# Optimization experiments

Measured on AMD Instinct MI355X. Metric: run time of the kernel, lower is better.

## Reference

```python
"""Hybrid decoder block: parallel GLA + S5 token mixers merged by per-channel sigmoid gates, then a squared-ReLU MLP, with sandwich RMSNorm and Hymba-style meta tokens.

Inputs: x (BATCH, SEQ, D_MODEL) plus parameters (stacked with a leading DEPTH axis per layer; meta tokens shared).
Output: (BATCH, SEQ, D_MODEL).
"""
import jax, jax.numpy as jnp
from jax import lax
import numpy as np

D_MODEL = 1024
BATCH = 8
SEQ = 4096
DEPTH = 1

N_META = 16
CHUNK = 64
N_PAD = CHUNK - N_META
GLA_HEADS = 4
GLA_DK = 128
GLA_DV = 256
GLA_KEY = GLA_HEADS * GLA_DK
GLA_VAL = GLA_HEADS * GLA_DV
GATE_RANK = 16
GATE_TAU = 16.0
SSM_WIDTH = D_MODEL
SSM_GROUP = 16
SSM_GROUPS = SSM_WIDTH // SSM_GROUP
SSM_STATE = 64
D_FF = 4 * D_MODEL
EPS = 1e-6

Q_END = GLA_KEY
K_END = Q_END + GLA_KEY
V_END = K_END + GLA_VAL
R_END = V_END + GLA_VAL
A_END = R_END + GATE_RANK
U_END = A_END + SSM_WIDTH
G1_END = U_END + D_MODEL
IN_WIDTH = G1_END + D_MODEL


def rmsnorm(x, g):
    xf = x.astype(jnp.float32)
    ms = jnp.mean(xf * xf, axis=-1, keepdims=True)
    return (xf * lax.rsqrt(ms + EPS) * g.astype(jnp.float32)).astype(x.dtype)


def gla_chunked(q, k, v, log_a):
    """Causal gated linear attention. q,k,log_a: (B,P,H,DK); v: (B,P,H,DV); P % CHUNK == 0.
    S_t = diag(alpha_t) S_{t-1} + k_t^T v_t ; o_t = q_t S_t."""
    bsz, p, h, dk = q.shape
    dv = v.shape[-1]
    nc = p // CHUNK

    def to_chunks(t):
        return t.reshape(bsz, nc, CHUNK, h, t.shape[-1]).transpose(1, 0, 3, 2, 4)

    qc, kc, vc = to_chunks(q), to_chunks(k), to_chunks(v)
    b = jnp.cumsum(to_chunks(log_a).astype(jnp.float32), axis=3)
    b_ref = b[:, :, :, CHUNK // 2:CHUNK // 2 + 1, :]
    q_in = qc * jnp.exp(b - b_ref)
    k_in = kc * jnp.exp(b_ref - b)
    mask = jnp.tril(jnp.ones((CHUNK, CHUNK), dtype=bool))
    scores = jnp.where(mask, jnp.einsum('nbhid,nbhjd->nbhij', q_in, k_in), 0.0)
    o_intra = jnp.einsum('nbhij,nbhjv->nbhiv', scores, vc.astype(jnp.float32))

    b_last = b[:, :, :, -1:, :]
    q_inter = qc * jnp.exp(b)
    k_state = kc * jnp.exp(b_last - b)
    decay_chunk = jnp.exp(b_last[:, :, :, 0, :])

    def step(state, inp):
        qi, ks, vv, dc = inp
        o = jnp.einsum('bhid,bhdv->bhiv', qi, state)
        new_state = dc[..., None] * state + jnp.einsum('bhjd,bhjv->bhdv', ks, vv.astype(jnp.float32))
        return new_state, o

    s0 = jnp.zeros((bsz, h, dk, dv), jnp.float32)
    _, o_inter = lax.scan(step, s0, (q_inter, k_state, vc, decay_chunk))
    o = (o_intra + o_inter).transpose(1, 0, 3, 2, 4).reshape(bsz, p, h, dv)
    return o.astype(v.dtype)


def _complex_combine(e1, e2):
    a1r, a1i, b1r, b1i = e1
    a2r, a2i, b2r, b2i = e2
    return (a2r * a1r - a2i * a1i,
            a2r * a1i + a2i * a1r,
            a2r * b1r - a2i * b1i + b2r,
            a2r * b1i + a2i * b1r + b2i)


def s5_ssm(u, a_re, a_im, log_step, b_re, b_im, c_re, c_im, d_skip):
    """Grouped complex-diagonal S5 layer, ZOH discretised. u: (B,P,SSM_WIDTH) -> (B,P,SSM_WIDTH).
    x_t = Lbar x_{t-1} + Bbar u_t ; y_t = Re(C x_t) + D u_t (per group of 16 channels)."""
    bsz, p, _ = u.shape
    g, n, hg = SSM_GROUPS, SSM_STATE, SSM_GROUP
    ar = a_re.astype(jnp.float32)
    ai = a_im.astype(jnp.float32)
    dt = jnp.exp(log_step.astype(jnp.float32))[:, None]
    mag = jnp.exp(ar * dt)
    lam_re, lam_im = mag * jnp.cos(ai * dt), mag * jnp.sin(ai * dt)
    zr, zi = lam_re - 1.0, lam_im
    den = ar * ar + ai * ai
    fr = (zr * ar + zi * ai) / den
    fi = (zi * ar - zr * ai) / den
    br, bi = b_re.astype(jnp.float32), b_im.astype(jnp.float32)
    bb_re = fr[..., None] * br - fi[..., None] * bi
    bb_im = fr[..., None] * bi + fi[..., None] * br
    cr, ci = c_re.astype(jnp.float32), c_im.astype(jnp.float32)

    nc = p // CHUNK
    uc = u.reshape(bsz, nc, CHUNK, g, hg).transpose(1, 0, 2, 3, 4)
    lam_b_re = jnp.broadcast_to(lam_re, (bsz, CHUNK, g, n))
    lam_b_im = jnp.broadcast_to(lam_im, (bsz, CHUNK, g, n))

    def step(carry, u_blk):
        h_re, h_im = carry
        uf = u_blk.astype(jnp.float32)
        bu_re = jnp.einsum('bcgh,gnh->bcgn', uf, bb_re)
        bu_im = jnp.einsum('bcgh,gnh->bcgn', uf, bb_im)
        acc_re, acc_im, x_re, x_im = lax.associative_scan(
            _complex_combine, (lam_b_re, lam_b_im, bu_re, bu_im), axis=1)
        s_re = x_re + acc_re * h_re[:, None] - acc_im * h_im[:, None]
        s_im = x_im + acc_re * h_im[:, None] + acc_im * h_re[:, None]
        y = jnp.einsum('bcgn,ghn->bcgh', s_re, cr) - jnp.einsum('bcgn,ghn->bcgh', s_im, ci)
        return (s_re[:, -1], s_im[:, -1]), y

    carry0 = (jnp.zeros((bsz, g, n), jnp.float32), jnp.zeros((bsz, g, n), jnp.float32))
    _, y = lax.scan(step, carry0, uc)
    y = y.transpose(1, 0, 2, 3, 4).reshape(bsz, p, g * hg)
    return (y + d_skip.astype(jnp.float32) * u.astype(jnp.float32)).astype(u.dtype)


def setup_inputs(seed: int = 0) -> dict:
    key = jax.random.key(seed)
    ks = jax.random.split(key, 24)
    nrm = lambda k, shape, s: jax.random.normal(k, shape, jnp.float32) * s
    gain = lambda k, shape: 1.0 + 0.05 * jax.random.normal(k, shape, jnp.float32)
    L = DEPTH
    x = jax.random.normal(ks[0], (BATCH, SEQ, D_MODEL), jnp.float32)
    meta_tokens = nrm(ks[1], (N_META, D_MODEL), 1.0)
    g_mix_pre = gain(ks[2], (L, D_MODEL))
    w_in = nrm(ks[3], (L, D_MODEL, IN_WIDTH), D_MODEL ** -0.5)
    w_gate_up = nrm(ks[4], (L, GATE_RANK, GLA_KEY), GATE_RANK ** -0.5)
    b_gate = 1.0 + 0.5 * jax.random.normal(ks[5], (L, GLA_KEY), jnp.float32)
    gla_norm_g = gain(ks[6], (L, GLA_HEADS, GLA_DV))
    w_o_gla = nrm(ks[7], (L, GLA_VAL, D_MODEL), GLA_VAL ** -0.5)
    n_idx = jnp.arange(SSM_STATE, dtype=jnp.float32)
    a_re = -0.5 + 0.01 * jax.random.normal(ks[8], (L, SSM_GROUPS, SSM_STATE), jnp.float32)
    a_im = jnp.broadcast_to(jnp.pi * n_idx, (L, SSM_GROUPS, SSM_STATE)) + 0.0
    log_step = jax.random.uniform(ks[9], (L, SSM_GROUPS), jnp.float32,
                                  minval=float(np.log(1e-3)), maxval=float(np.log(1e-1)))
    b_re = nrm(ks[10], (L, SSM_GROUPS, SSM_STATE, SSM_GROUP), (2 * SSM_GROUP) ** -0.5)
    b_im = nrm(ks[11], (L, SSM_GROUPS, SSM_STATE, SSM_GROUP), (2 * SSM_GROUP) ** -0.5)
    c_re = nrm(ks[12], (L, SSM_GROUPS, SSM_GROUP, SSM_STATE), (2 * SSM_STATE) ** -0.5)
    c_im = nrm(ks[13], (L, SSM_GROUPS, SSM_GROUP, SSM_STATE), (2 * SSM_STATE) ** -0.5)
    d_skip = nrm(ks[14], (L, SSM_WIDTH), 1.0)
    w_glu = nrm(ks[15], (L, SSM_WIDTH, 2 * D_MODEL), SSM_WIDTH ** -0.5)
    b_glu = nrm(ks[16], (L, 2 * D_MODEL), 0.02)
    w_out = nrm(ks[17], (L, D_MODEL, D_MODEL), D_MODEL ** -0.5)
    g_mix_post = gain(ks[18], (L, D_MODEL))
    g_ffn_pre = gain(ks[19], (L, D_MODEL))
    w_ff1 = nrm(ks[20], (L, D_MODEL, D_FF), D_MODEL ** -0.5)
    w_ff2 = nrm(ks[21], (L, D_FF, D_MODEL), D_FF ** -0.5)
    g_ffn_post = gain(ks[22], (L, D_MODEL))
    return {"x": x, "meta_tokens": meta_tokens, "g_mix_pre": g_mix_pre, "w_in": w_in,
            "w_gate_up": w_gate_up, "b_gate": b_gate, "gla_norm_g": gla_norm_g, "w_o_gla": w_o_gla,
            "a_re": a_re, "a_im": a_im, "log_step": log_step, "b_re": b_re, "b_im": b_im,
            "c_re": c_re, "c_im": c_im, "d_skip": d_skip, "w_glu": w_glu, "b_glu": b_glu,
            "w_out": w_out, "g_mix_post": g_mix_post, "g_ffn_pre": g_ffn_pre, "w_ff1": w_ff1,
            "w_ff2": w_ff2, "g_ffn_post": g_ffn_post}


def reference(x, meta_tokens, g_mix_pre, w_in, w_gate_up, b_gate, gla_norm_g, w_o_gla,
              a_re, a_im, log_step, b_re, b_im, c_re, c_im, d_skip, w_glu, b_glu,
              w_out, g_mix_post, g_ffn_pre, w_ff1, w_ff2, g_ffn_post):
    bsz, seq, dm = x.shape
    meta = jnp.broadcast_to(meta_tokens.astype(x.dtype)[None], (bsz, N_META, dm))
    h = jnp.concatenate([meta, x], axis=1)
    p = N_PAD + N_META + seq

    def pad(t):
        return jnp.pad(t, ((0, 0), (N_PAD, 0), (0, 0)))

    def heads(t, d):
        return t.reshape(bsz, p, GLA_HEADS, d)

    for l in range(DEPTH):
        xn = rmsnorm(h, g_mix_pre[l])
        proj = xn @ w_in[l]
        q = proj[..., :Q_END]
        k = proj[..., Q_END:K_END]
        v = proj[..., K_END:V_END]
        r = proj[..., V_END:R_END]
        a_low = proj[..., R_END:A_END]
        u = proj[..., A_END:U_END]
        z_gla = proj[..., U_END:G1_END]
        z_ssm = proj[..., G1_END:]

        log_a = jax.nn.log_sigmoid((a_low @ w_gate_up[l] + b_gate[l]).astype(jnp.float32)) / GATE_TAU
        o = gla_chunked(heads(pad(q), GLA_DK) * (GLA_DK ** -0.5), heads(pad(k), GLA_DK),
                        heads(pad(v), GLA_DV), heads(pad(log_a), GLA_DK))[:, N_PAD:]
        o = rmsnorm(o, gla_norm_g[l]).reshape(bsz, N_META + seq, GLA_VAL) * jax.nn.silu(r)
        y_gla = o @ w_o_gla[l]

        y_s = s5_ssm(pad(u), a_re[l], a_im[l], log_step[l], b_re[l], b_im[l],
                     c_re[l], c_im[l], d_skip[l])[:, N_PAD:]
        g_s = jax.nn.gelu(y_s)
        glu = g_s @ w_glu[l] + b_glu[l]
        y_ssm = glu[..., :D_MODEL] * jax.nn.sigmoid(glu[..., D_MODEL:])

        mixed = jax.nn.sigmoid(z_gla) * y_gla + jax.nn.sigmoid(z_ssm) * y_ssm
        h = h + rmsnorm(mixed @ w_out[l], g_mix_post[l])

        hn = rmsnorm(h, g_ffn_pre[l])
        f = jnp.square(jax.nn.relu(hn @ w_ff1[l])) @ w_ff2[l]
        h = h + rmsnorm(f, g_ffn_post[l])

    return h[:, N_META:]
```

## Files before the change

### kernel.hip

```cpp
#include <hip/hip_runtime.h>
#include <cstdio>
#include <cstdint>

#ifndef PROBE_REP_MASK
#define PROBE_REP_MASK 0
#endif
#ifndef MK_N_LAUNCHES
#define MK_N_LAUNCHES 1
#endif

namespace pg8 {
#define PG8_LAS __attribute__((address_space(3)))
typedef unsigned short bf16_t;
typedef short bf16x8 __attribute__((ext_vector_type(8)));
typedef float f32x4 __attribute__((ext_vector_type(4)));
typedef float f32x2 __attribute__((ext_vector_type(2)));
typedef unsigned u32x4 __attribute__((ext_vector_type(4)));
constexpr int BM = 256, BK = 64, HALF = 128, HTB = HALF * BK * 2, STAGE_BYTES = 8 * HTB, NXCD = 8, WGM = 8;

__host__ __device__ __forceinline__ int lds_byte(int r, int c) { const int st = (r >> 4) * 2 + (c >> 5), rr = r & 15, cc = c & 31, ob = rr * 64 + cc * 2; return st * 1024 + (ob ^ (((ob >> 9) & 1) << 5)); }
__host__ __device__ __forceinline__ void stage_rc(int b, int& R, int& C) { const int st = b / 1024, sb = b % 1024, swz = sb ^ (((sb >> 9) & 1) << 5); R = (st >> 1) * 16 + swz / 64; C = (st & 1) * 32 + (swz % 64) / 2; }
__host__ __device__ __forceinline__ int perm32(int rho) { const int n = rho >> 4, i = rho & 15; return 8 * (i >> 2) + 4 * n + (i & 3); }

struct Unit { int pm, pn; };
struct Gemm { const bf16_t* A; const bf16_t* Bt; int lda, ldb, K, tstepB_rows; };

struct StaticOrder {
    int nM, nN, nwg, G, c;
    __host__ __device__ void init(int M, int N, int G_, int c_) { nM = M / BM; nN = N / BM; nwg = nM * nN; G = G_; c = c_; }
    __host__ __device__ bool next(int i, Unit& u) const {
        const long L = (long)i * G + c; if (L >= nwg) return false;
        int wgid = (int)L; { const int q = nwg / NXCD, r = nwg % NXCD, xcd = wgid % NXCD, off = wgid / NXCD; wgid = (xcd < r ? xcd * (q + 1) : r * (q + 1) + (xcd - r) * q) + off; }
        const int nig = WGM * nN, gid = wgid / nig, fm = gid * WGM, gsz = (nM - fm) < WGM ? (nM - fm) : WGM;
        u.pm = fm + ((wgid % nig) % gsz); u.pn = (wgid % nig) / gsz; return true;
    }
};
struct GroupOrder {
    int G, c;
    __host__ __device__ bool next(int i, Unit& u) const { const int L = i * G + c; if (L >= 512) return false; u.pm = L; u.pn = L >> 3; return true; }
};

__device__ __forceinline__ unsigned cvt_pk_bf16(float lo, float hi) { unsigned r; asm volatile("v_cvt_pk_bf16_f32 %0, %1, %2" : "=v"(r) : "v"(lo), "v"(hi)); return r; }
__device__ __forceinline__ float bflo(unsigned w) { return __uint_as_float(w << 16); }
__device__ __forceinline__ float bfhi(unsigned w) { return __uint_as_float(w & 0xffff0000u); }
__device__ __forceinline__ float sigmoidf_(float x) { return __builtin_amdgcn_rcpf(1.0f + __expf(-x)); }
__device__ __forceinline__ float logsigf_(float x) { return fminf(x, 0.f) - log1pf(__expf(-fabsf(x))); }
__device__ __forceinline__ float gelu_tanh(float x) { const float z = 0.7978845608028654f * (x + 0.044715f * x * x * x); return x * __builtin_amdgcn_rcpf(1.0f + __expf(-2.0f * z)); }
__device__ __forceinline__ u32x4 pack8(const f32x4& a, const f32x4& b) { u32x4 w; w.x = cvt_pk_bf16(a[0], a[1]); w.y = cvt_pk_bf16(a[2], a[3]); w.z = cvt_pk_bf16(b[0], b[1]); w.w = cvt_pk_bf16(b[2], b[3]); return w; }

struct EpiF32 {
    static constexpr bool PERM = false;
    float* C; int ldc;
    __device__ __forceinline__ void operator()(const f32x4 (&acc)[2][2][4][2], const Unit& u, int wr, int wc, int fr, int fq) const {
        const int row0 = u.pm * BM + wr * 64 + fr, col0 = u.pn * BM + wc * 32 + 4 * fq;
#pragma unroll
        for (int ai = 0; ai < 2; ++ai)
#pragma unroll
            for (int m = 0; m < 4; ++m) { float* rowp = C + (size_t)(row0 + ai * HALF + m * 16) * ldc + col0;
#pragma unroll
                for (int bj = 0; bj < 2; ++bj)
#pragma unroll
                    for (int n = 0; n < 2; ++n) *(f32x4*)(rowp + bj * HALF + n * 16) = acc[ai][bj][m][n]; }
    }
};
struct EpiIn {
    static constexpr bool PERM = true;
    bf16_t *Q, *K, *V, *SR, *UH, *SZG, *SZS, *LA; const float* b_gate;
    template <int KIND>
    __device__ __forceinline__ void run(const f32x4 (&acc)[2][2][4][2], bf16_t* base, int ld, int row0, int col0) const {
#pragma unroll
        for (int bj = 0; bj < 2; ++bj) {
            const int c = col0 + bj * HALF;
            f32x4 b0 = (f32x4){0.f, 0.f, 0.f, 0.f}, b1 = b0;
            if (KIND == 5) { b0 = *(const f32x4*)(b_gate + c); b1 = *(const f32x4*)(b_gate + c + 4); }
#pragma unroll
            for (int ai = 0; ai < 2; ++ai)
#pragma unroll
                for (int m = 0; m < 4; ++m) {
                    const int row = row0 + ai * HALF + m * 16;
                    f32x4 v0 = acc[ai][bj][m][0], v1 = acc[ai][bj][m][1];
                    if (KIND == 0) { v0 = v0 * 0.08838834764831845f; v1 = v1 * 0.08838834764831845f; }
                    if (KIND == 2) {
#pragma unroll
                        for (int j = 0; j < 4; ++j) { v0[j] = v0[j] * sigmoidf_(v0[j]); v1[j] = v1[j] * sigmoidf_(v1[j]); } }
                    if (KIND == 4) {
#pragma unroll
                        for (int j = 0; j < 4; ++j) { v0[j] = sigmoidf_(v0[j]); v1[j] = sigmoidf_(v1[j]); } }
                    if (KIND == 5) {
#pragma unroll
                        for (int j = 0; j < 4; ++j) { v0[j] = logsigf_(v0[j] + b0[j]) * 0.0625f; v1[j] = logsigf_(v1[j] + b1[j]) * 0.0625f; } }
                    bf16_t* p = (KIND == 3) ? base + ((size_t)((c >> 4) * 2048 + (row >> 4)) * 384 + (row & 15) * 16 + (c & 15))
                                            : base + ((size_t)row * ld + c);
                    *(u32x4*)p = pack8(v0, v1);
                }
        }
    }
    __device__ __forceinline__ void operator()(const f32x4 (&acc)[2][2][4][2], const Unit& u, int wr, int wc, int fr, int fq) const {
        const int pn = u.pn; const int row0 = u.pm * BM + wr * 64 + fr, cw = wc * 32 + 8 * fq;
        if (pn < 2)       run<0>(acc, Q, 512, row0, pn * 256 + cw);
        else if (pn < 4)  run<1>(acc, K, 512, row0, (pn - 2) * 256 + cw);
        else if (pn < 8)  run<1>(acc, V, 1024, row0, (pn - 4) * 256 + cw);
        else if (pn < 12) run<2>(acc, SR, 1024, row0, (pn - 8) * 256 + cw);
        else if (pn < 16) run<3>(acc, UH, 0, row0, (pn - 12) * 256 + cw);
        else if (pn < 20) run<4>(acc, SZG, 1024, row0, (pn - 16) * 256 + cw);
        else if (pn < 24) run<4>(acc, SZS, 1024, row0, (pn - 20) * 256 + cw);
        else              run<5>(acc, LA, 512, row0, (pn - 24) * 256 + cw);
    }
};
struct EpiE {
    static constexpr bool PERM = true;
    bf16_t* UH;
    __device__ __forceinline__ void operator()(const f32x4 (&acc)[2][2][4][2], const Unit& u, int wr, int wc, int fr, int fq) const {
        const int row0 = u.pm * BM + wr * 64 + fr, col0 = 256 + wc * 32 + 8 * fq;
#pragma unroll
        for (int ai = 0; ai < 2; ++ai)
#pragma unroll
            for (int m = 0; m < 4; ++m) *(u32x4*)(UH + (size_t)(row0 + ai * HALF + m * 16) * 384 + col0) = pack8(acc[ai][0][m][0], acc[ai][0][m][1]);
    }
};
struct EpiS {
    static constexpr bool PERM = true;
    bf16_t* GS;
    __device__ __forceinline__ void operator()(const f32x4 (&acc)[2][2][4][2], const Unit& u, int wr, int wc, int fr, int fq) const {
        const int g = u.pn; const int rg0 = (u.pm & 7) * BM + wr * 64 + fr;
        bf16_t* base = GS + ((size_t)(rg0 * 16 + wc * 2 + (fq >> 1)) * 1024 + g * 16 + (fq & 1) * 8);
#pragma unroll
        for (int ai = 0; ai < 2; ++ai)
#pragma unroll
            for (int m = 0; m < 4; ++m) {
#pragma unroll
                for (int bj = 0; bj < 2; ++bj) {
                    f32x4 v0 = acc[ai][bj][m][0], v1 = acc[ai][bj][m][1];
#pragma unroll
                    for (int j = 0; j < 4; ++j) { v0[j] = gelu_tanh(v0[j]); v1[j] = gelu_tanh(v1[j]); }
                    *(u32x4*)(base + (size_t)(ai * HALF + m * 16) * 16384 + bj * 8192) = pack8(v0, v1); }
                asm volatile("" ::: "memory"); }
    }
};
struct EpiYG {
    static constexpr bool PERM = true;
    const bf16_t* SZG; bf16_t* YG;
    __device__ __forceinline__ void operator()(const f32x4 (&acc)[2][2][4][2], const Unit& u, int wr, int wc, int fr, int fq) const {
        const int row0 = u.pm * BM + wr * 64 + fr, col0 = u.pn * BM + wc * 32 + 8 * fq;
#pragma unroll
        for (int ai = 0; ai < 2; ++ai)
#pragma unroll
            for (int m = 0; m < 4; ++m)
#pragma unroll
                for (int bj = 0; bj < 2; ++bj) { const size_t off = (size_t)(row0 + ai * HALF + m * 16) * 1024 + col0 + bj * HALF;
                    const u32x4 z = *(const u32x4*)(SZG + off); f32x4 v0 = acc[ai][bj][m][0], v1 = acc[ai][bj][m][1];
                    v0[0] *= bflo(z.x); v0[1] *= bfhi(z.x); v0[2] *= bflo(z.y); v0[3] *= bfhi(z.y); v1[0] *= bflo(z.z); v1[1] *= bfhi(z.z); v1[2] *= bflo(z.w); v1[3] *= bfhi(z.w);
                    *(u32x4*)(YG + off) = pack8(v0, v1); }
    }
};
struct EpiGlu {
    static constexpr bool PERM = true;
    const bf16_t *YG, *SZS; bf16_t* MIX; const float* b_glu;
    __device__ __forceinline__ void operator()(const f32x4 (&acc)[2][2][4][2], const Unit& u, int wr, int wc, int fr, int fq) const {
        const int row0 = u.pm * BM + wr * 64 + fr, c = u.pn * HALF + wc * 32 + 8 * fq;
        const f32x4 bv0 = *(const f32x4*)(b_glu + c), bv1 = *(const f32x4*)(b_glu + c + 4), bg0 = *(const f32x4*)(b_glu + 1024 + c), bg1 = *(const f32x4*)(b_glu + 1024 + c + 4);
#pragma unroll
        for (int ai = 0; ai < 2; ++ai)
#pragma unroll
            for (int m = 0; m < 4; ++m) { const size_t off = (size_t)(row0 + ai * HALF + m * 16) * 1024 + c;
                const u32x4 y = *(const u32x4*)(YG + off), z = *(const u32x4*)(SZS + off);
                f32x4 v0 = acc[ai][0][m][0] + bv0, v1 = acc[ai][0][m][1] + bv1, g0 = acc[ai][1][m][0] + bg0, g1 = acc[ai][1][m][1] + bg1;
#pragma unroll
                for (int j = 0; j < 4; ++j) { v0[j] *= sigmoidf_(g0[j]); v1[j] *= sigmoidf_(g1[j]); }
                v0[0] = bflo(y.x) + bflo(z.x) * v0[0]; v0[1] = bfhi(y.x) + bfhi(z.x) * v0[1]; v0[2] = bflo(y.y) + bflo(z.y) * v0[2]; v0[3] = bfhi(y.y) + bfhi(z.y) * v0[3];
                v1[0] = bflo(y.z) + bflo(z.z) * v1[0]; v1[1] = bfhi(y.z) + bfhi(z.z) * v1[1]; v1[2] = bflo(y.w) + bflo(z.w) * v1[2]; v1[3] = bfhi(y.w) + bfhi(z.w) * v1[3];
                *(u32x4*)(MIX + off) = pack8(v0, v1); }
    }
};
struct EpiRelu2 {
    static constexpr bool PERM = true;
    bf16_t* O; int ldc;
    __device__ __forceinline__ void operator()(const f32x4 (&acc)[2][2][4][2], const Unit& u, int wr, int wc, int fr, int fq) const {
        const int row0 = u.pm * BM + wr * 64 + fr, col0 = u.pn * BM + wc * 32 + 8 * fq;
#pragma unroll
        for (int ai = 0; ai < 2; ++ai)
#pragma unroll
            for (int m = 0; m < 4; ++m)
#pragma unroll
                for (int bj = 0; bj < 2; ++bj) { f32x4 v0 = acc[ai][bj][m][0], v1 = acc[ai][bj][m][1];
#pragma unroll
                    for (int j = 0; j < 4; ++j) { const float a = fmaxf(v0[j], 0.f), b = fmaxf(v1[j], 0.f); v0[j] = a * a; v1[j] = b * b; }
                    *(u32x4*)(O + (size_t)(row0 + ai * HALF + m * 16) * ldc + col0 + bj * HALF) = pack8(v0, v1); }
    }
};

template <class Epi, class Sched, bool ALIGN_EPI>
__device__ __forceinline__ void gemm_phase(PG8_LAS unsigned char* lds, const Gemm g, const Sched& S, const Epi& E, const int wid  ) {
    int lane_ = (int)__builtin_amdgcn_mbcnt_hi(~0u, __builtin_amdgcn_mbcnt_lo(~0u, 0u)); asm volatile("" : "+v"(lane_));
    const int lane = lane_, tid = wid * 64 + lane, wr = wid >> 2, wc = wid & 3, fr = lane & 15, fq = lane >> 4;
    const int nt = g.K / BK;
    unsigned voffA[2], voffB[2];
#pragma unroll
    for (int i = 0; i < 2; ++i) { int R, C; stage_rc(tid * 16 + i * 8192, R, C); const int Rb = Epi::PERM ? ((R & ~31) + perm32(R & 31)) : R;
        voffA[i] = (unsigned)(R * g.lda + C) * 2u; voffB[i] = (unsigned)(Rb * g.ldb + C) * 2u; }
    const size_t kstep = (size_t)(BK * 2);
    const size_t hstepA = (size_t)HALF * g.lda * 2, hstepB = (size_t)HALF * g.ldb * 2;
    const size_t tstepA = 2 * hstepA, tstepB = (size_t)g.tstepB_rows * g.ldb * 2;
    const unsigned ldsw = (unsigned)wid * 1024u;
    const int aoff = lds_byte(wr * 64 + fr, fq * 8), boff = lds_byte(wc * 32 + fr, fq * 8);
#define PG8_SA(b, h) (((b) * 2 + (h)) * HTB)
#define PG8_SB(b, h) ((4 + (b) * 2 + (h)) * HTB)
#define PG8_STAGE(bufoff, gbase, voff) do { _Pragma("unroll") for (int _i = 0; _i < 2; ++_i) \
        __builtin_amdgcn_global_load_lds((const unsigned*)((const char*)(gbase) + (voff)[_i]), (PG8_LAS unsigned*)(lds + (bufoff) + ldsw + _i * 8192), 16, 0, 0); } while (0)
#define PG8_LDA(dst, b, h) do { _Pragma("unroll") for (int m = 0; m < 4; ++m) _Pragma("unroll") for (int k = 0; k < 2; ++k) dst[m][k] = *(const PG8_LAS bf16x8*)(lds + PG8_SA(b, h) + aoff + m * 2048 + k * 1024); } while (0)
#define PG8_LDB(dst, b, h) do { _Pragma("unroll") for (int n = 0; n < 2; ++n) _Pragma("unroll") for (int k = 0; k < 2; ++k) dst[n][k] = *(const PG8_LAS bf16x8*)(lds + PG8_SB(b, h) + boff + n * 2048 + k * 1024); } while (0)
#define PG8_MMA(ai, bj, At, Bt) do { __builtin_amdgcn_s_setprio(1); _Pragma("unroll") for (int m = 0; m < 4; ++m) _Pragma("unroll") for (int n = 0; n < 2; ++n) _Pragma("unroll") for (int k = 0; k < 2; ++k) \
        acc[ai][bj][m][n] = __builtin_amdgcn_mfma_f32_16x16x32_bf16(Bt[n][k], At[m][k], acc[ai][bj][m][n], 0, 0, 0); __builtin_amdgcn_s_setprio(0); } while (0)
#define PG8_WAIT_V(n) asm volatile("s_waitcnt vmcnt(" #n ")" ::: "memory")
#define PG8_WAIT_L(n) asm volatile("s_waitcnt lgkmcnt(" #n ")" ::: "memory")
#define PG8_BAR __builtin_amdgcn_s_barrier()
#define PG8_SCHED __builtin_amdgcn_sched_barrier(0)
    Unit cur, nxt; int ui = 0;
    if (!S.next(0, cur)) return;
    f32x4 acc[2][2][4][2];
#pragma unroll
    for (int a = 0; a < 2; ++a)
#pragma unroll
        for (int b = 0; b < 2; ++b)
#pragma unroll
            for (int m = 0; m < 4; ++m)
#pragma unroll
                for (int n = 0; n < 2; ++n) acc[a][b][m][n] = (f32x4){0.f, 0.f, 0.f, 0.f};
    bf16x8 At[4][2], B0[2][2], B1[2][2];
    const char* cA = (const char*)g.A + (size_t)cur.pm * tstepA; const char* cB = (const char*)g.Bt + (size_t)cur.pn * tstepB;
    PG8_STAGE(PG8_SB(0, 0), cB, voffB); PG8_STAGE(PG8_SB(0, 1), cB + hstepB, voffB); PG8_STAGE(PG8_SA(0, 0), cA, voffA); PG8_STAGE(PG8_SA(0, 1), cA + hstepA, voffA);
    if (wr == 1) PG8_BAR;
    PG8_WAIT_V(2); PG8_BAR;
    PG8_STAGE(PG8_SB(1, 0), cB + kstep, voffB); PG8_STAGE(PG8_SA(1, 0), cA + kstep, voffA); PG8_STAGE(PG8_SB(1, 1), cB + hstepB + kstep, voffB);
    PG8_WAIT_V(6); PG8_BAR;
    for (;;) {
        const bool has_next = S.next(ui + 1, nxt);
        const char* nA = has_next ? (const char*)g.A + (size_t)nxt.pm * tstepA : cA; const char* nB = has_next ? (const char*)g.Bt + (size_t)nxt.pn * tstepB : cB;
        for (int t = 0; t < nt; t += 2) {
            const bool last = (t == nt - 2);
            const char* a1 = cA + (size_t)(t + 1) * kstep;
            const char* a2 = last ? nA : cA + (size_t)(t + 2) * kstep; const char* b2 = last ? nB : cB + (size_t)(t + 2) * kstep;
            const char* a3 = a2 + kstep; const char* b3 = b2 + kstep;
            PG8_LDB(B0, 0, 0); PG8_LDB(B1, 0, 1); PG8_SCHED; PG8_LDA(At, 0, 0); PG8_STAGE(PG8_SA(1, 1), a1 + hstepA, voffA);
            PG8_WAIT_V(8); PG8_WAIT_L(0); PG8_BAR; PG8_MMA(0, 0, At, B0); PG8_MMA(0, 1, At, B1); PG8_BAR; PG8_SCHED;
            PG8_LDA(At, 0, 1); PG8_STAGE(PG8_SB(0, 0), b2, voffB); PG8_STAGE(PG8_SB(0, 1), b2 + hstepB, voffB); PG8_STAGE(PG8_SA(0, 0), a2, voffA);
            PG8_WAIT_V(8); PG8_WAIT_L(0); PG8_BAR; PG8_MMA(1, 0, At, B0); PG8_MMA(1, 1, At, B1); PG8_BAR; PG8_SCHED;
            PG8_LDB(B0, 1, 0); PG8_LDB(B1, 1, 1); PG8_SCHED; PG8_LDA(At, 1, 0); PG8_STAGE(PG8_SA(0, 1), a2 + hstepA, voffA);
            PG8_WAIT_V(8); PG8_WAIT_L(0); PG8_BAR; PG8_MMA(0, 0, At, B0); PG8_MMA(0, 1, At, B1); PG8_BAR; PG8_SCHED;
            PG8_LDA(At, 1, 1); PG8_STAGE(PG8_SB(1, 0), b3, voffB); PG8_STAGE(PG8_SB(1, 1), b3 + hstepB, voffB); PG8_STAGE(PG8_SA(1, 0), a3, voffA);
            PG8_WAIT_V(8); PG8_WAIT_L(0); PG8_BAR; PG8_MMA(1, 0, At, B0); PG8_MMA(1, 1, At, B1); PG8_BAR; PG8_SCHED;
        }
        if constexpr (ALIGN_EPI) { if (wr == 0) PG8_BAR; }
        { int le = (int)__builtin_amdgcn_mbcnt_hi(~0u, __builtin_amdgcn_mbcnt_lo(~0u, 0u)); asm volatile("" : "+v"(le)); E(acc, cur, wr, wc, le & 15, le >> 4); }
        if (!has_next) break;
#pragma unroll
        for (int a = 0; a < 2; ++a)
#pragma unroll
            for (int b = 0; b < 2; ++b)
#pragma unroll
                for (int m = 0; m < 4; ++m)
#pragma unroll
                    for (int n = 0; n < 2; ++n) acc[a][b][m][n] = (f32x4){0.f, 0.f, 0.f, 0.f};
        cur = nxt; cA = nA; cB = nB; ++ui;
        if constexpr (ALIGN_EPI) { if (wr == 1) PG8_BAR; }
    }
    PG8_WAIT_V(0);
    if constexpr (!ALIGN_EPI) { if (wr == 0) PG8_BAR; }
    PG8_BAR;
#undef PG8_SA
#undef PG8_SB
#undef PG8_STAGE
#undef PG8_LDA
#undef PG8_LDB
#undef PG8_MMA
#undef PG8_WAIT_V
#undef PG8_WAIT_L
#undef PG8_BAR
#undef PG8_SCHED
}
}

constexpr int NWAVES = 8;
constexpr int BATCH = 8, SEQ = 4096, D = 1024, M = BATCH * SEQ, NMETA = 16;
constexpr int NH = 4, DKH = 128, DVH = 256, GKEY = 512, GVAL = 1024, RANK = 16;
constexpr int SG = 64, SHG = 16, SN = 64, FF = 4096, IN_W = 6160, NIN = 6656;
constexpr int SRC_A = 3072, SRC_U = 3088;
constexpr float EPS = 1e-6f;
constexpr int N_LAUNCHES = MK_N_LAUNCHES;
constexpr int N_PHASES = 11;

constexpr size_t MiB = 1u << 20;
constexpr size_t WS_CTL = 0, CTL_ZERO_BYTES = 1 * MiB;
constexpr size_t WS_SMALL = 1 * MiB;
constexpr size_t WS_WIN = 2 * MiB, WS_WO = 15 * MiB, WS_WGLU = 17 * MiB, WS_WOUT = 21 * MiB, WS_WFF1 = 23 * MiB, WS_WFF2 = 31 * MiB;
constexpr size_t WS_TZ = 39 * MiB;
constexpr size_t WS_MS = 51 * MiB;
constexpr size_t WS_XN = 56 * MiB;
constexpr size_t WS_Q = 120 * MiB, WS_K = 152 * MiB, WS_V = 184 * MiB, WS_SR = 248 * MiB, WS_LA = 312 * MiB, WS_UH = 344 * MiB;
constexpr size_t WS_GS = 120 * MiB;
constexpr size_t WS_YG = 184 * MiB;
constexpr size_t WS_MIX = 248 * MiB;
constexpr size_t WS_T = 312 * MiB;
constexpr size_t WS_F1 = 120 * MiB;
constexpr size_t WS_T2 = 376 * MiB;
constexpr size_t WS_DS = 440 * MiB;
constexpr size_t WS_END = 504 * MiB;
constexpr size_t SM_KM = 0;
constexpr size_t SM_VM = SM_KM + 16 * 512 * 4;
constexpr size_t SM_AL = SM_VM + 16 * 1024 * 4;
constexpr size_t SM_UM = SM_AL + 16 * 16 * 4;
constexpr size_t SM_L16 = SM_UM + 16 * 1024 * 4;
constexpr size_t SM_HM = SM_L16 + 64 * 64 * 2 * 4;
constexpr size_t SM_END = SM_HM + 64 * 128 * 4;
static_assert(SM_END <= MiB, "small region");
constexpr int CW_BAR = 4096;

constexpr int RING_BYTES = 139264;
constexpr int LDSCTL_OFF = RING_BYTES, MISC_OFF = LDSCTL_OFF + 320;
constexpr int LDS_BYTES = 147456;

#define GAS __attribute__((address_space(1)))
#define LAS __attribute__((address_space(3)))
typedef unsigned short bf16;
typedef unsigned v4u __attribute__((ext_vector_type(4)));
typedef unsigned v2u __attribute__((ext_vector_type(2)));
typedef float f32x4 __attribute__((ext_vector_type(4)));
typedef float f32x16 __attribute__((ext_vector_type(16)));
typedef short bf16x8 __attribute__((ext_vector_type(8)));
#define LDS_WAIT() asm volatile("s_waitcnt lgkmcnt(0)" ::: "memory")
#define VM_WAIT() asm volatile("s_waitcnt vmcnt(0)" ::: "memory")
__device__ __forceinline__ unsigned f2bf(float f) { unsigned u = __builtin_bit_cast(unsigned, f); return (u + 0x7fffu + ((u >> 16) & 1u)) >> 16; }
__device__ __forceinline__ unsigned pk2(float lo, float hi) { return f2bf(lo) | (f2bf(hi) << 16); }
__device__ __forceinline__ float bf2f(bf16 b) { return __uint_as_float((unsigned)b << 16); }

#define XB_TMO      128
#define XB_XCNT(j)  (256  + 64 * (j))
#define XB_XSUB(j)  (1280 + 64 * (j))
#define XB_XGEN(j)  (2304 + 64 * (j))
#define XB_TOP      3328
#define XB_TOPGEN   3392
#define XCD_BAR_WORDS 3456
#define XB_SPIN_CAP (1u << 18)
__device__ __forceinline__ unsigned xb_ld(unsigned* p)              { return __hip_atomic_load(p, __ATOMIC_RELAXED, __HIP_MEMORY_SCOPE_AGENT); }
__device__ __forceinline__ unsigned xb_add(unsigned* p, unsigned v) { return __hip_atomic_fetch_add(p, v, __ATOMIC_RELAXED, __HIP_MEMORY_SCOPE_AGENT); }
__device__ __forceinline__ unsigned xb_xcc_id() { return (unsigned)__builtin_amdgcn_s_getreg((3 << 11) | 20) & 0xFu; }
#define XB_SPIN(cond, bar) do { unsigned _sp = 0; while (cond) { __builtin_amdgcn_s_sleep(1); \
    if ((++_sp & 255u) == 0u) { if (xb_ld(&(bar)[XB_TMO])) break; if (_sp > XB_SPIN_CAP) { atomicAdd(&(bar)[XB_TMO], 1u); break; } } } } while (0)
struct XcdBarrier { unsigned* bar; unsigned x; volatile LAS unsigned* st; };
__device__ __forceinline__ XcdBarrier xcd_barrier_post(unsigned* bar, volatile LAS unsigned* st, bool t0) {
    XcdBarrier b; b.bar = bar; b.x = xb_xcc_id(); b.st = st;
    if (t0) (void)xb_add(&bar[XB_XCNT(b.x)], 1u);
    return b;
}
__device__ __forceinline__ void xcd_barrier_complete(unsigned* bar, unsigned x, unsigned& nloc, unsigned& nx) {
    const unsigned G = gridDim.x * gridDim.y * gridDim.z;
    unsigned sum, cnt, mine, sp = 0u;
    for (;;) {
        sum = 0u; cnt = 0u; mine = 0u;
#pragma unroll
        for (unsigned j = 0; j < 16; ++j) { const unsigned c = xb_ld(&bar[XB_XCNT(j)]); sum += c; cnt += (c > 0u) ? 1u : 0u; mine = (j == x) ? c : mine; }
        if (sum == G) break;
        __builtin_amdgcn_s_sleep(1);
        if ((++sp & 255u) == 0u) { if (xb_ld(&bar[XB_TMO])) break; if (sp > XB_SPIN_CAP) { atomicAdd(&bar[XB_TMO], 1u); break; } }
    }
    nloc = mine > 0u ? mine : 1u; nx = cnt > 0u ? cnt : 1u;
}
__device__ __forceinline__ void xcd_barrier(const XcdBarrier& b, bool t0) {
    asm volatile("s_waitcnt vmcnt(0)" ::: "memory");
    __syncthreads();
    if (t0) {
        unsigned* bar = b.bar;
        __builtin_amdgcn_s_waitcnt(0);
        unsigned nloc = b.st[0], nx = b.st[1];
        if (nloc == 0u) { xcd_barrier_complete(bar, b.x, nloc, nx); b.st[0] = nloc; b.st[1] = nx; }
        const unsigned old = xb_add(&bar[XB_XSUB(b.x)], 1u);
        const unsigned gen = old / nloc;
        if (old + 1u == (gen + 1u) * nloc) {
            __builtin_amdgcn_fence(__ATOMIC_RELEASE, "agent");
            asm volatile("s_waitcnt vmcnt(0)" ::: "memory");
            const unsigned og = xb_add(&bar[XB_TOP], 1u);
            const unsigned tg = og / nx;
            if (og + 1u == (tg + 1u) * nx) xb_add(&bar[XB_TOPGEN], 1u);
            else XB_SPIN(xb_ld(&bar[XB_TOPGEN]) == tg, bar);
            __builtin_amdgcn_fence(__ATOMIC_ACQUIRE, "agent");
            xb_add(&bar[XB_XGEN(b.x)], 1u);
            asm volatile("s_waitcnt vmcnt(0)" ::: "memory");
        } else {
            XB_SPIN(xb_ld(&bar[XB_XGEN(b.x)]) == gen, bar);
            __builtin_amdgcn_fence(__ATOMIC_ACQUIRE, "agent");
            asm volatile("s_waitcnt vmcnt(0)" ::: "memory");
        }
    }
    __syncthreads();
}

struct Args { const float* in[24]; float* out; unsigned char* ws; int ph_lo, ph_hi, li, pad; };

__device__ __forceinline__ int launder_idx(int i) { asm volatile("" : "+s"(i)); return i; }
__device__ __forceinline__ float wave_sum(float v) {
#pragma unroll
    for (int o = 1; o < 64; o <<= 1) v += __shfl_xor(v, o);
    return v;
}

__device__ __forceinline__ void p0_transpose_item(const float* W, int ldw, int src_col0, int K, bf16* WT, int dst_row0, LAS float* scr, int kb, int lane) {
    const int k0 = 64 * kb;
#pragma unroll 16
    for (int i = 0; i < 32; ++i) { const int kk = 2 * i + (lane >> 5); scr[kk * 33 + (lane & 31)] = W[(size_t)(k0 + kk) * ldw + src_col0 + (lane & 31)]; }
    LDS_WAIT(); asm volatile("" ::: "memory");
    const int c = lane & 7;
#pragma unroll
    for (int j = 0; j < 4; ++j) { const int n = (lane >> 3) + 8 * j; const LAS float* s = scr + (8 * c) * 33 + n;
        v4u o; o.x = pk2(s[0 * 33], s[1 * 33]); o.y = pk2(s[2 * 33], s[3 * 33]); o.z = pk2(s[4 * 33], s[5 * 33]); o.w = pk2(s[6 * 33], s[7 * 33]);
        *(GAS v4u*)(WT + (size_t)(dst_row0 + n) * K + k0 + 8 * c) = o; }
    LDS_WAIT(); asm volatile("" ::: "memory");
}
__device__ __forceinline__ void rms_row_to_bf16(const float* xrow, const float* gain, bf16* orow, int lane) {
    const GAS f32x4* xr = (const GAS f32x4*)xrow + lane; const GAS f32x4* gr = (const GAS f32x4*)gain + lane;
    f32x4 v[4]; float s = 0.f;
#pragma unroll
    for (int j = 0; j < 4; ++j) { v[j] = xr[64 * j]; s += (v[j].x * v[j].x + v[j].y * v[j].y) + (v[j].z * v[j].z + v[j].w * v[j].w); }
    const float rs = 1.0f / sqrtf(wave_sum(s) * (1.f / 1024.f) + EPS);
    GAS unsigned long long* o8 = (GAS unsigned long long*)orow + lane;
#pragma unroll
    for (int j = 0; j < 4; ++j) { const f32x4 g = gr[64 * j];
        o8[64 * j] = (unsigned long long)pk2(v[j].x * rs * g.x, v[j].y * rs * g.y) | ((unsigned long long)pk2(v[j].z * rs * g.z, v[j].w * rs * g.w) << 32); }
}
struct cpx { float r, i; };
__device__ __forceinline__ cpx cmul(cpx a, cpx b) { return cpx{a.r * b.r - a.i * b.i, a.r * b.i + a.i * b.r}; }

namespace gla {
typedef short s16x4 __attribute__((ext_vector_type(4)));
typedef short v4i16_t __attribute__((ext_vector_type(4)));
constexpr int QP = 136, XP = 160, VP = 288, PP = 72, OP = 264;
constexpr int O_QE = 0, O_B = 17408, O_KI = O_B + 33792, O_KX = O_KI + 17408, O_V = O_KX + 64 * XP * 2, O_P = O_V + 64 * VP * 2, O_DK = O_P + 64 * PP * 2, O_TOT = O_DK + 512, O_END = O_TOT + 2048;
static_assert(O_END <= RING_BYTES, "gla lds");
__device__ __forceinline__ s16x4 tr4(const LAS unsigned char* p) { return __builtin_bit_cast(s16x4, __builtin_amdgcn_ds_read_tr16_b64_v4i16((LAS v4i16_t*)p)); }
__device__ __forceinline__ bf16x8 cat8(s16x4 a, s16x4 b) { return __builtin_shufflevector(a, b, 0, 1, 2, 3, 4, 5, 6, 7); }

struct Pref { unsigned la[16]; v4u k[2], q[2], v[4]; };
__device__ __forceinline__ void prefetch_la(Pref& pf, const bf16* __restrict__ LAg, int m0, int h, int tid) {
    const bf16* lp = LAg + (size_t)(m0 + 16 * (tid >> 7)) * GKEY + h * DKH + (tid & 127);
#pragma unroll
    for (int i = 0; i < 16; ++i) pf.la[i] = (unsigned)lp[(size_t)i * GKEY];
}
__device__ __forceinline__ void prefetch_v(Pref& pf, const bf16* __restrict__ Vg, int m0, int h, int tid) {
#pragma unroll
    for (int j = 0; j < 4; ++j) pf.v[j] = *(const GAS v4u*)(Vg + (size_t)(m0 + (tid >> 5) + 16 * j) * GVAL + h * DVH + (tid & 31) * 8);
}
template <bool WANT_O>
__device__ __forceinline__ void prefetch_kq(Pref& pf, const bf16* __restrict__ Qg, const bf16* __restrict__ Kg, int m0, int h, int tid) {
#pragma unroll
    for (int i = 0; i < 2; ++i) { const size_t o = (size_t)(m0 + (tid >> 4) + 32 * i) * GKEY + h * DKH + (tid & 15) * 8;
        pf.k[i] = *(const GAS v4u*)(Kg + o); if (WANT_O) pf.q[i] = *(const GAS v4u*)(Qg + o); }
}
template <bool WANT_O>
__device__ __forceinline__ void prefetch(Pref& pf, const bf16* __restrict__ Qg, const bf16* __restrict__ Kg, const bf16* __restrict__ LAg, const bf16* __restrict__ Vg, int m0, int h, int tid) {
    prefetch_la(pf, LAg, m0, h, tid); prefetch_v(pf, Vg, m0, h, tid); prefetch_kq<WANT_O>(pf, Qg, Kg, m0, h, tid);
}

template <bool WANT_O>
__device__ __forceinline__ void chunk(LAS unsigned char* lds, const bf16* __restrict__ Qg, const bf16* __restrict__ Kg, const bf16* __restrict__ LAg, const bf16* __restrict__ Vg,
                                      const bf16* __restrict__ SRg, const float* __restrict__ gn, bf16* __restrict__ OG, int m0, int m0n, int h, f32x16 (&S)[4], Pref& pf, float& dsum,
                                      int tid, int wid, int lane) {
    LAS bf16* QE = (LAS bf16*)(lds + O_QE); LAS float* Bm = (LAS float*)(lds + O_B); LAS bf16* OT = (LAS bf16*)(lds + O_B); LAS bf16* KI = (LAS bf16*)(lds + O_KI);
    LAS bf16* KX = (LAS bf16*)(lds + O_KX); LAS bf16* Vs = (LAS bf16*)(lds + O_V); LAS bf16* P = (LAS bf16*)(lds + O_P);
    LAS float* DKs = (LAS float*)(lds + O_DK); LAS float* TOT = (LAS float*)(lds + O_TOT);
    const int kc = tid & 127, tq = tid >> 7;
    float c16[16];
    { float run = 0.f;
#pragma unroll
      for (int i = 0; i < 16; ++i) { run += pg8::bflo(pf.la[i]); c16[i] = run; }
      TOT[tq * 128 + kc] = run; }
    if (m0n >= 0) prefetch_la(pf, LAg, m0n, h, tid);
    LDS_WAIT(); __builtin_amdgcn_s_barrier(); asm volatile("" ::: "memory");
    { const float t0 = TOT[kc], t1 = TOT[128 + kc], t2 = TOT[256 + kc], t3 = TOT[384 + kc];
      const float off = tq == 0 ? 0.f : (tq == 1 ? t0 : (tq == 2 ? t0 + t1 : t0 + t1 + t2));
      if (tq == 0) dsum += (t0 + t1) + (t2 + t3);
#pragma unroll
      for (int i = 0; i < 16; ++i) Bm[(16 * tq + i) * 128 + kc] = off + c16[i]; }
#pragma unroll
    for (int j = 0; j < 4; ++j) *(LAS v4u*)(Vs + ((tid >> 5) + 16 * j) * VP + (tid & 31) * 8) = pf.v[j];
    if (m0n >= 0) prefetch_v(pf, Vg, m0n, h, tid);
    LDS_WAIT(); __builtin_amdgcn_s_barrier(); asm volatile("" ::: "memory");
    { const int kblk = (tid & 15) * 8, b16 = kblk & ~15, p0 = b16 + ((kblk & 8) ? 4 : 0), p1 = b16 + ((kblk & 8) ? 12 : 8);
#pragma unroll
      for (int i = 0; i < 2; ++i) { const int t = (tid >> 4) + 32 * i;
        const f32x4 b0 = *(const LAS f32x4*)(Bm + t * 128 + kblk), b1 = *(const LAS f32x4*)(Bm + t * 128 + kblk + 4);
        float e[8], r[8];
#pragma unroll
        for (int j = 0; j < 4; ++j) { e[j] = __expf(b0[j]); e[4 + j] = __expf(b1[j]); }
#pragma unroll
        for (int j = 0; j < 8; ++j) r[j] = __builtin_amdgcn_rcpf(e[j]);
        const v4u kw = pf.k[i];
        const float k0 = pg8::bflo(kw.x) * r[0], k1 = pg8::bfhi(kw.x) * r[1], k2 = pg8::bflo(kw.y) * r[2], k3 = pg8::bfhi(kw.y) * r[3];
        const float k4 = pg8::bflo(kw.z) * r[4], k5 = pg8::bfhi(kw.z) * r[5], k6 = pg8::bflo(kw.w) * r[6], k7 = pg8::bfhi(kw.w) * r[7];
        const unsigned w0 = pk2(k0, k1), w1 = pk2(k2, k3), w2 = pk2(k4, k5), w3 = pk2(k6, k7);
        *(LAS v4u*)(KX + t * XP + kblk) = (v4u){w0, w1, w2, w3};
        if (WANT_O) {
            *(LAS v2u*)(KI + t * QP + p0) = (v2u){w0, w1}; *(LAS v2u*)(KI + t * QP + p1) = (v2u){w2, w3};
            const v4u qw = pf.q[i];
            const unsigned q0 = pk2(pg8::bflo(qw.x) * e[0], pg8::bfhi(qw.x) * e[1]), q1 = pk2(pg8::bflo(qw.y) * e[2], pg8::bfhi(qw.y) * e[3]);
            const unsigned q2 = pk2(pg8::bflo(qw.z) * e[4], pg8::bfhi(qw.z) * e[5]), q3 = pk2(pg8::bflo(qw.w) * e[6], pg8::bfhi(qw.w) * e[7]);
            *(LAS v2u*)(QE + t * QP + p0) = (v2u){q0, q1}; *(LAS v2u*)(QE + t * QP + p1) = (v2u){q2, q3};
        } }
      if (tid < 16) { const f32x4 l0 = *(const LAS f32x4*)(Bm + 63 * 128 + 8 * tid), l1 = *(const LAS f32x4*)(Bm + 63 * 128 + 8 * tid + 4);
        *(LAS f32x4*)(DKs + 8 * tid) = (f32x4){__expf(l0[0]), __expf(l0[1]), __expf(l0[2]), __expf(l0[3])};
        *(LAS f32x4*)(DKs + 8 * tid + 4) = (f32x4){__expf(l1[0]), __expf(l1[1]), __expf(l1[2]), __expf(l1[3])}; } }
    if (m0n >= 0) prefetch_kq<WANT_O>(pf, Qg, Kg, m0n, h, tid);
    LDS_WAIT(); __builtin_amdgcn_s_barrier(); asm volatile("" ::: "memory");
    const int fr = lane & 15, fq = lane >> 4, r = lane & 31, hh = lane >> 5, v0 = 32 * wid;
    const int trq = (lane & 15) >> 2, trp = lane & 3, blk = (lane >> 4) & 1;
    v4u sw[4];
    const size_t gbase = (size_t)(m0 + (tid >> 3)) * GVAL + h * DVH + (tid & 7) * 8;
    if (WANT_O) {
#pragma unroll
        for (int j = 0; j < 4; ++j) sw[j] = *(const GAS v4u*)(SRg + gbase + 64 * j);
    }
    if (WANT_O) {
#pragma unroll
        for (int rep = 0; rep < 2; ++rep) {
            const int idx = wid + 8 * rep;
            if (idx < 10) {
                const int ti = idx >= 6 ? 3 : (idx >= 3 ? 2 : (idx >= 1 ? 1 : 0)), si = idx - (ti * (ti + 1)) / 2;
                pg8::f32x4 acc = (pg8::f32x4){0.f, 0.f, 0.f, 0.f};
#pragma unroll
                for (int ks = 0; ks < 4; ++ks) {
                    const bf16x8 a = *(const LAS bf16x8*)(QE + (16 * ti + fr) * QP + 32 * ks + 8 * fq);
                    const bf16x8 b = *(const LAS bf16x8*)(KI + (16 * si + fr) * QP + 32 * ks + 8 * fq);
                    acc = __builtin_amdgcn_mfma_f32_16x16x32_bf16(a, b, acc, 0, 0, 0);
                }
                const int s = 16 * si + fr;
#pragma unroll
                for (int rg = 0; rg < 4; ++rg) { const int t = 16 * ti + 4 * fq + rg; P[t * PP + s] = (bf16)f2bf(s <= t ? acc[rg] : 0.f); }
            }
        }
        LDS_WAIT(); __builtin_amdgcn_s_barrier(); asm volatile("" ::: "memory");
    }
    bf16x8 vf[4];
    { const LAS unsigned char* vb = (const LAS unsigned char*)Vs + (8 * hh + trq) * (VP * 2) + (v0 + 16 * blk + 4 * trp) * 2;
#pragma unroll
      for (int ks = 0; ks < 4; ++ks) vf[ks] = cat8(tr4(vb + (16 * ks) * (VP * 2)), tr4(vb + (16 * ks + 4) * (VP * 2))); }
    f32x16 o[2];
    if (WANT_O) {
#pragma unroll
        for (int tt = 0; tt < 2; ++tt) {
#pragma unroll
            for (int j = 0; j < 16; ++j) o[tt][j] = 0.f;
#pragma unroll
            for (int ks = 0; ks < 4; ++ks) if (tt == 1 || ks < 2) {
                const bf16x8 a = *(const LAS bf16x8*)(P + (32 * tt + r) * PP + 16 * ks + 8 * hh);
                o[tt] = __builtin_amdgcn_mfma_f32_32x32x16_bf16(a, vf[ks], o[tt], 0, 0, 0);
            }
        }
#pragma unroll
        for (int kt = 0; kt < 4; ++kt)
#pragma unroll
            for (int s2 = 0; s2 < 2; ++s2) {
                v4u bw; bw.x = pk2(S[kt][8 * s2 + 0], S[kt][8 * s2 + 1]); bw.y = pk2(S[kt][8 * s2 + 2], S[kt][8 * s2 + 3]);
                bw.z = pk2(S[kt][8 * s2 + 4], S[kt][8 * s2 + 5]); bw.w = pk2(S[kt][8 * s2 + 6], S[kt][8 * s2 + 7]);
                const bf16x8 bfr = __builtin_bit_cast(bf16x8, bw);
#pragma unroll
                for (int tt = 0; tt < 2; ++tt) {
                    const bf16x8 a = *(const LAS bf16x8*)(QE + (32 * tt + r) * QP + 32 * kt + 16 * s2 + 8 * hh);
                    o[tt] = __builtin_amdgcn_mfma_f32_32x32x16_bf16(a, bfr, o[tt], 0, 0, 0);
                }
            }
    }
    { const LAS unsigned char* kb = (const LAS unsigned char*)KX + (8 * hh + trq) * (XP * 2) + (16 * blk + 4 * trp) * 2;
#pragma unroll
      for (int kt = 0; kt < 4; ++kt) {
#pragma unroll
        for (int ks = 0; ks < 4; ++ks) {
            const bf16x8 a = cat8(tr4(kb + (16 * ks) * (XP * 2) + 64 * kt), tr4(kb + (16 * ks + 4) * (XP * 2) + 64 * kt));
            S[kt] = __builtin_amdgcn_mfma_f32_32x32x16_bf16(a, vf[ks], S[kt], 0, 0, 0);
        }
#pragma unroll
        for (int g4 = 0; g4 < 4; ++g4) { const f32x4 d4 = *(const LAS f32x4*)(DKs + 32 * kt + 8 * g4 + 4 * hh);
#pragma unroll
            for (int e = 0; e < 4; ++e) S[kt][4 * g4 + e] *= d4[e]; }
      } }
    if (WANT_O) {
#pragma unroll
        for (int tt = 0; tt < 2; ++tt)
#pragma unroll
            for (int j = 0; j < 16; ++j) OT[(32 * tt + (j & 3) + 8 * (j >> 2) + 4 * hh) * OP + v0 + r] = (bf16)f2bf(o[tt][j]);
        LDS_WAIT(); __builtin_amdgcn_s_barrier(); asm volatile("" ::: "memory");
        const int t = tid >> 3, part = tid & 7;
        v4u ow[4]; float q = 0.f;
#pragma unroll
        for (int j = 0; j < 4; ++j) ow[j] = *(const LAS v4u*)(OT + t * OP + part * 8 + 64 * j);
#pragma unroll
        for (int j = 0; j < 4; ++j) { const float a0 = pg8::bflo(ow[j].x), a1 = pg8::bfhi(ow[j].x), a2 = pg8::bflo(ow[j].y), a3 = pg8::bfhi(ow[j].y), a4 = pg8::bflo(ow[j].z), a5 = pg8::bfhi(ow[j].z), a6 = pg8::bflo(ow[j].w), a7 = pg8::bfhi(ow[j].w);
            q += (a0 * a0 + a1 * a1) + (a2 * a2 + a3 * a3) + (a4 * a4 + a5 * a5) + (a6 * a6 + a7 * a7); }
        q += __shfl_xor(q, 1); q += __shfl_xor(q, 2); q += __shfl_xor(q, 4);
        const float rs = 1.0f / sqrtf(q * (1.f / 256.f) + EPS);
#pragma unroll
        for (int j = 0; j < 4; ++j) { const f32x4 g0 = *(const GAS f32x4*)(gn + h * DVH + part * 8 + 64 * j), g1 = *(const GAS f32x4*)(gn + h * DVH + part * 8 + 64 * j + 4);
            v4u w;
            w.x = pk2(pg8::bflo(ow[j].x) * rs * g0[0] * pg8::bflo(sw[j].x), pg8::bfhi(ow[j].x) * rs * g0[1] * pg8::bfhi(sw[j].x));
            w.y = pk2(pg8::bflo(ow[j].y) * rs * g0[2] * pg8::bflo(sw[j].y), pg8::bfhi(ow[j].y) * rs * g0[3] * pg8::bfhi(sw[j].y));
            w.z = pk2(pg8::bflo(ow[j].z) * rs * g1[0] * pg8::bflo(sw[j].z), pg8::bfhi(ow[j].z) * rs * g1[1] * pg8::bfhi(sw[j].z));
            w.w = pk2(pg8::bflo(ow[j].w) * rs * g1[2] * pg8::bflo(sw[j].w), pg8::bfhi(ow[j].w) * rs * g1[3] * pg8::bfhi(sw[j].w));
            *(GAS v4u*)(OG + gbase + 64 * j) = w; }
    }
}

__device__ __forceinline__ void meta_state(LAS unsigned char* lds, const float* KM, const float* VM, const float* AL, const float* wgu, const float* bgate, int h, f32x16 (&S)[4], int tid, int wid, int lane) {
    LAS float* LM = (LAS float*)lds;
    LAS float* KS = (LAS float*)(lds + 8192);
    const int kc = tid & 127, part = tid >> 7;
#pragma unroll
    for (int i = 0; i < 4; ++i) { const int s = 4 * part + i; float z = bgate[h * DKH + kc];
#pragma unroll
        for (int rr = 0; rr < RANK; ++rr) z += AL[s * RANK + rr] * wgu[rr * GKEY + h * DKH + kc];
        LM[s * 128 + kc] = pg8::logsigf_(z) * 0.0625f; }
    LDS_WAIT(); __syncthreads();
    if (part == 0) { float suf = 0.f;
        for (int s = 15; s >= 0; --s) { KS[s * 128 + kc] = KM[s * GKEY + h * DKH + kc] * __expf(suf); suf += LM[s * 128 + kc]; } }
    LDS_WAIT(); __syncthreads();
    const int r = lane & 31, hh = lane >> 5, v0 = 32 * wid;
    float vm[16];
#pragma unroll
    for (int s = 0; s < 16; ++s) vm[s] = VM[s * GVAL + h * DVH + v0 + r];
#pragma unroll
    for (int kt = 0; kt < 4; ++kt)
#pragma unroll
        for (int g4 = 0; g4 < 4; ++g4) { f32x4 a = (f32x4){0.f, 0.f, 0.f, 0.f};
#pragma unroll
            for (int s = 0; s < 16; ++s) a += *(const LAS f32x4*)(KS + s * 128 + 32 * kt + 8 * g4 + 4 * hh) * vm[s];
#pragma unroll
            for (int e = 0; e < 4; ++e) S[kt][4 * g4 + e] = a[e]; }
    LDS_WAIT(); __syncthreads();
}
}

__global__ void __launch_bounds__(NWAVES * 64, 2) fwd_kernel(Args args) {
    extern __shared__ __attribute__((aligned(16))) unsigned char lds_raw[];
    LAS unsigned char* lds = (LAS unsigned char*)lds_raw;
    volatile LAS unsigned* MISC = (volatile LAS unsigned*)(lds + MISC_OFF);
    const int G = gridDim.x; const int bx = blockIdx.x; const int vcu = (G % 8 == 0) ? (bx % 8) * (G / 8) + bx / 8 : bx;
    const int wave = __builtin_amdgcn_readfirstlane((int)threadIdx.x >> 6);
#define LANE_ID() ((int)__builtin_amdgcn_mbcnt_hi(~0u, __builtin_amdgcn_mbcnt_lo(~0u, 0u)))
#define T0() (wave == 0 && LANE_ID() == 0)
#define PHASE_IDS() int lane_ = LANE_ID(); asm volatile("" : "+v"(lane_)); const int lane = lane_, tid = wave * 64 + lane; const int gw = vcu * NWAVES + wave, NGW = G * NWAVES; (void)tid; (void)gw; (void)NGW
    unsigned char* ws = args.ws;
    unsigned* ctl = (unsigned*)(ws + WS_CTL);
#define INP(i) (args.in[launder_idx(i)])
#define x_in INP(0)
#define meta_tokens INP(1)
#define g_mix_pre INP(2)
#define w_in INP(3)
#define w_gate_up INP(4)
#define b_gate INP(5)
#define gla_norm_g INP(6)
#define w_o_gla INP(7)
#define a_re INP(8)
#define a_im INP(9)
#define log_step INP(10)
#define b_re INP(11)
#define b_im INP(12)
#define c_re INP(13)
#define c_im INP(14)
#define d_skip INP(15)
#define w_glu INP(16)
#define b_glu INP(17)
#define w_out INP(18)
#define g_mix_post INP(19)
#define g_ffn_pre INP(20)
#define w_ff1 INP(21)
#define w_ff2 INP(22)
#define g_ffn_post INP(23)
    float* out = args.out;
    bf16* WT_in = (bf16*)(ws + WS_WIN); bf16* WT_o = (bf16*)(ws + WS_WO); bf16* WT_glu = (bf16*)(ws + WS_WGLU); bf16* WT_out = (bf16*)(ws + WS_WOUT);
    bf16* WT_ff1 = (bf16*)(ws + WS_WFF1); bf16* WT_ff2 = (bf16*)(ws + WS_WFF2); bf16* TZ = (bf16*)(ws + WS_TZ); bf16* MS = (bf16*)(ws + WS_MS);
    bf16* XN = (bf16*)(ws + WS_XN); bf16* OG = XN; bf16* HN = XN;
    bf16* Qb = (bf16*)(ws + WS_Q); bf16* Kb = (bf16*)(ws + WS_K); bf16* Vb = (bf16*)(ws + WS_V); bf16* SR = (bf16*)(ws + WS_SR); bf16* LAb = (bf16*)(ws + WS_LA); bf16* UH = (bf16*)(ws + WS_UH);
    bf16* GS = (bf16*)(ws + WS_GS); bf16* YG = (bf16*)(ws + WS_YG); bf16* MIX = (bf16*)(ws + WS_MIX); float* T1 = (float*)(ws + WS_T);
    bf16* F1 = (bf16*)(ws + WS_F1); float* T2 = (float*)(ws + WS_T2);
    bf16* SZG = (bf16*)out; bf16* SZS = (bf16*)out + (size_t)M * D;
    float* KM = (float*)(ws + WS_SMALL + SM_KM); float* VM = (float*)(ws + WS_SMALL + SM_VM); float* AL = (float*)(ws + WS_SMALL + SM_AL);
    float* UM = (float*)(ws + WS_SMALL + SM_UM); float* L16 = (float*)(ws + WS_SMALL + SM_L16);
    float* HM = (float*)(ws + WS_SMALL + SM_HM);
    float* DS = (float*)(ws + WS_DS); float* DD = (float*)(ws + WS_DS + 32 * MiB);

    for (int u = wave * 64 + LANE_ID(); u < (LDS_BYTES - LDSCTL_OFF) / 4; u += NWAVES * 64) ((LAS unsigned*)(lds + LDSCTL_OFF))[u] = 0u;
    __syncthreads();
    XcdBarrier bar; bar.bar = ctl + CW_BAR; bar.x = 0; bar.st = nullptr;
    if (N_LAUNCHES == 1) bar = xcd_barrier_post(ctl + CW_BAR, MISC + 8, T0());
    const int lo = args.ph_lo, hi = args.ph_hi;
#define IN(k) (lo <= (k) && (k) < hi)
#define SEAM(k) do { if (IN(k) && IN((k) + 1)) xcd_barrier(bar, T0()); } while (0)

    if (IN(0)) for (int rep_ = 0; rep_ <= ((PROBE_REP_MASK >> 0) & 1); ++rep_) {
        PHASE_IDS();
        if (vcu < 41) {
            const float* meta_p = meta_tokens; const float* gpre_p = g_mix_pre; const float* w_in_p = w_in;
            LAS float* XNM = (LAS float*)lds;
            LAS float* PART = (LAS float*)(lds + 65536);
#pragma unroll
            for (int rr = 0; rr < 2; ++rr) { const int row = 2 * wave + rr;
                const GAS f32x4* xr = (const GAS f32x4*)(meta_p + (size_t)row * D) + lane; const GAS f32x4* gr = (const GAS f32x4*)gpre_p + lane;
                f32x4 v[4]; float s = 0.f;
#pragma unroll
                for (int j = 0; j < 4; ++j) { v[j] = xr[64 * j]; s += (v[j].x * v[j].x + v[j].y * v[j].y) + (v[j].z * v[j].z + v[j].w * v[j].w); }
                const float rs = 1.0f / sqrtf(wave_sum(s) * (1.f / 1024.f) + EPS);
#pragma unroll
                for (int j = 0; j < 4; ++j) { const f32x4 g = gr[64 * j]; *(LAS f32x4*)(XNM + row * 1024 + 4 * lane + 256 * j) = (f32x4){v[j].x * rs * g.x, v[j].y * rs * g.y, v[j].z * rs * g.z, v[j].w * rs * g.w}; } }
            LDS_WAIT(); __syncthreads();
            const int it = vcu; int src, ncol; float* dst; int dld, dcol;
            if (it < 8)       { src = 512 + 64 * it;          ncol = 64; dst = KM; dld = 512;  dcol = 64 * it; }
            else if (it < 24) { src = 1024 + 64 * (it - 8);   ncol = 64; dst = VM; dld = 1024; dcol = 64 * (it - 8); }
            else if (it == 24){ src = SRC_A;                  ncol = 16; dst = AL; dld = 16;   dcol = 0; }
            else              { src = SRC_U + 64 * (it - 25); ncol = 64; dst = UM; dld = 1024; dcol = 64 * (it - 25); }
            float acc[16];
#pragma unroll
            for (int rr = 0; rr < 16; ++rr) acc[rr] = 0.f;
            const bool colok = lane < ncol;
            for (int k4 = 0; k4 < 32; ++k4) { const int k = 128 * wave + 4 * k4;
                float wv[4];
#pragma unroll
                for (int e = 0; e < 4; ++e) wv[e] = colok ? w_in_p[(size_t)(k + e) * IN_W + src + lane] : 0.f;
#pragma unroll
                for (int rr = 0; rr < 16; ++rr) { const f32x4 xv = *(const LAS f32x4*)(XNM + rr * 1024 + k); acc[rr] += (xv.x * wv[0] + xv.y * wv[1]) + (xv.z * wv[2] + xv.w * wv[3]); } }
#pragma unroll
            for (int rr = 0; rr < 16; ++rr) PART[(wave * 16 + rr) * 64 + lane] = acc[rr];
            LDS_WAIT(); __syncthreads();
#pragma unroll
            for (int e = 0; e < 2; ++e) { const int idx = tid + 512 * e, rr = idx >> 6, col = idx & 63; float s = 0.f;
#pragma unroll
                for (int w = 0; w < 8; ++w) s += PART[(w * 16 + rr) * 64 + col];
                if (col < ncol) dst[rr * dld + dcol + col] = s; }
            LDS_WAIT(); __syncthreads();
        }
        LAS float* scr = (LAS float*)(lds + wave * 17408);
        constexpr int I_IN = 192 * 16, I_O = 32 * 16, I_GLU = 64 * 16, I_OUT = 32 * 16, I_FF1 = 128 * 16, I_FF2 = 32 * 64;
        constexpr int I_WA = 8 * 128, I_SSM = 64 * 16, I_T = I_IN + I_O + I_GLU + I_OUT + I_FF1 + I_FF2;
        if (gw < I_SSM) {
            const float* a_re_p = a_re; const float* a_im_p = a_im; const float* ls_p = log_step; const float* b_re_p = b_re; const float* b_im_p = b_im;
            const float* c_re_p = c_re; const float* c_im_p = c_im; const float* dsk_p = d_skip;
            const int g = gw >> 4, d = gw & 15, n = lane;
            LAS float* BBr = scr;
            LAS float* BBi = scr + 1024;
            LAS float* CWr = scr + 2048;
            LAS float* CWi = scr + 2048 + 1040;
            const float ar = a_re_p[g * SN + n], ai = a_im_p[g * SN + n], dt = expf(ls_p[g]);
            const float mag = expf(ar * dt), lr = mag * cosf(ai * dt), li = mag * sinf(ai * dt);
            const float zr = lr - 1.0f, zi = li, den = ar * ar + ai * ai, fre = (zr * ar + zi * ai) / den, fim = (zi * ar - zr * ai) / den;
            float bbr[16], bbi[16];
            { f32x4 br4[4], bi4[4];
#pragma unroll
              for (int q = 0; q < 4; ++q) { br4[q] = *(const GAS f32x4*)(b_re_p + (g * SN + n) * SHG + 4 * q); bi4[q] = *(const GAS f32x4*)(b_im_p + (g * SN + n) * SHG + 4 * q); }
#pragma unroll
              for (int j = 0; j < 16; ++j) { const float br = br4[j >> 2][j & 3], bi = bi4[j >> 2][j & 3];
                bbr[j] = fre * br - fim * bi; bbi[j] = fre * bi + fim * br; BBr[n * 16 + j] = bbr[j]; BBi[n * 16 + j] = bbi[j]; } }
            auto powl = [&](int pw) { const float mg = expf((float)pw * (ar * dt)), an = (float)pw * (ai * dt); return cpx{mg * cosf(an), mg * sinf(an)}; };
            const cpx wd = powl(d), wd1 = powl(d + 1), w15 = powl(15 - d);
            float cr16[16], ci16[16];
#pragma unroll
            for (int i = 0; i < 16; ++i) { cr16[i] = c_re_p[(g * SHG + i) * SN + n]; ci16[i] = c_im_p[(g * SHG + i) * SN + n]; }
#pragma unroll
            for (int i = 0; i < 16; ++i) { const cpx cw = cmul(cpx{cr16[i], ci16[i]}, wd); CWr[i * 65 + n] = cw.r; CWi[i * 65 + n] = cw.i; }
            LDS_WAIT(); asm volatile("" ::: "memory");
            {
                const int i = lane >> 2, j0 = (lane & 3) * 4; float a4[4] = {0.f, 0.f, 0.f, 0.f};
#pragma unroll 8
                for (int nn = 0; nn < SN; ++nn) { const float cwr = CWr[i * 65 + nn], cwi = CWi[i * 65 + nn];
                    const f32x4 br = *(const LAS f32x4*)(BBr + nn * 16 + j0), bi = *(const LAS f32x4*)(BBi + nn * 16 + j0);
#pragma unroll
                    for (int e = 0; e < 4; ++e) a4[e] += cwr * br[e] - cwi * bi[e]; }
                if (d == 0) {
#pragma unroll
                    for (int e = 0; e < 4; ++e) if (i == j0 + e) a4[e] += dsk_p[g * SHG + i]; }
                const v2u val = (v2u){pk2(a4[0], a4[1]), pk2(a4[2], a4[3])}, zero = (v2u){0u, 0u};
                for (int t = d; t < 16; ++t) *(GAS v2u*)(TZ + (size_t)(g * 256 + 16 * t + i) * 384 + 16 * (t - d) + j0) = val;
                if (d >= 1) for (int t = 0; t + d < 16; ++t) *(GAS v2u*)(TZ + (size_t)(g * 256 + 16 * t + i) * 384 + 16 * (t + d) + j0) = zero;
            }
#pragma unroll
            for (int i = 0; i < 16; ++i) { const cpx cl = cmul(cpx{cr16[i], ci16[i]}, wd1);
                TZ[(size_t)(g * 256 + 16 * d + i) * 384 + 256 + n] = (bf16)f2bf(cl.r); TZ[(size_t)(g * 256 + 16 * d + i) * 384 + 320 + n] = (bf16)f2bf(-cl.i); }
            { unsigned pr[8], pi[8];
#pragma unroll
                for (int j = 0; j < 16; j += 2) { const cpx v0 = cmul(w15, cpx{bbr[j], bbi[j]}), v1 = cmul(w15, cpx{bbr[j + 1], bbi[j + 1]}); pr[j >> 1] = pk2(v0.r, v1.r); pi[j >> 1] = pk2(v0.i, v1.i); }
                GAS v4u* p0 = (GAS v4u*)(MS + (size_t)(g * 128 + n) * 256 + 16 * d); p0[0] = (v4u){pr[0], pr[1], pr[2], pr[3]}; p0[1] = (v4u){pr[4], pr[5], pr[6], pr[7]};
                GAS v4u* p1 = (GAS v4u*)(MS + (size_t)(g * 128 + 64 + n) * 256 + 16 * d); p1[0] = (v4u){pi[0], pi[1], pi[2], pi[3]}; p1[1] = (v4u){pi[4], pi[5], pi[6], pi[7]}; }
            if (d == 0) { const cpx w16 = powl(16); L16[(g * SN + n) * 2] = w16.r; L16[(g * SN + n) * 2 + 1] = w16.i; }
            LDS_WAIT(); asm volatile("" ::: "memory");
        }
        if (gw >= NGW - I_WA) {
            const float* w_in_p = w_in; const float* wgu_p = w_gate_up;
            const int r = gw - (NGW - I_WA), nb = r >> 7, kb = r & 127, n = 64 * nb + lane;
            float wg[16];
#pragma unroll
            for (int rr = 0; rr < 16; ++rr) wg[rr] = wgu_p[rr * GKEY + n];
            float o8[8];
#pragma unroll
            for (int e = 0; e < 8; ++e) { const float* wr_ = w_in_p + (size_t)(8 * kb + e) * IN_W + SRC_A; float sacc = 0.f;
#pragma unroll
                for (int rr = 0; rr < 16; ++rr) sacc += wr_[rr] * wg[rr];
                o8[e] = sacc; }
            *(GAS v4u*)(WT_in + (size_t)(6144 + n) * D + 8 * kb) = (v4u){pk2(o8[0], o8[1]), pk2(o8[2], o8[3]), pk2(o8[4], o8[5]), pk2(o8[6], o8[7])};
        }
        {
            const float* w_in_p = w_in; const float* w_o_p = w_o_gla; const float* w_glu_p = w_glu; const float* w_out_p = w_out; const float* w_ff1_p = w_ff1; const float* w_ff2_p = w_ff2;
            for (int it = gw; it < I_T; it += NGW) {
                int r = it;
                if (r < I_IN) { const int rb = r >> 4, kb = r & 15, d0 = 32 * rb; p0_transpose_item(w_in_p, IN_W, d0 < 3072 ? d0 : d0 + 16, D, WT_in, d0, scr, kb, lane); continue; } r -= I_IN;
                if (r < I_O) { const int rb = r >> 4, kb = r & 15; p0_transpose_item(w_o_p, D, 32 * rb, GVAL, WT_o, 32 * rb, scr, kb, lane); continue; } r -= I_O;
                if (r < I_GLU) { const int rb = r >> 4, kb = r & 15, d0 = 32 * rb, pn = d0 >> 8, wi = d0 & 255;
                    p0_transpose_item(w_glu_p, 2 * D, wi < 128 ? 128 * pn + wi : 1024 + 128 * pn + (wi - 128), D, WT_glu, d0, scr, kb, lane); continue; } r -= I_GLU;
                if (r < I_OUT) { const int rb = r >> 4, kb = r & 15; p0_transpose_item(w_out_p, D, 32 * rb, D, WT_out, 32 * rb, scr, kb, lane); continue; } r -= I_OUT;
                if (r < I_FF1) { const int rb = r >> 4, kb = r & 15; p0_transpose_item(w_ff1_p, FF, 32 * rb, D, WT_ff1, 32 * rb, scr, kb, lane); continue; } r -= I_FF1;
                { const int rb = r >> 6, kb = r & 63; p0_transpose_item(w_ff2_p, D, 32 * rb, FF, WT_ff2, 32 * rb, scr, kb, lane); }
            }
        }
        {
            const float* xp = x_in; const float* gp = g_mix_pre;
            const GAS f32x4* gr = (const GAS f32x4*)gp + lane;
            f32x4 gv[4];
#pragma unroll
            for (int j = 0; j < 4; ++j) gv[j] = gr[64 * j];
            const int gw2 = (vcu - 41) * NWAVES + wave, NGW2 = (G - 41) * NWAVES;
            if (vcu >= 41)
            for (int m = gw2; m < M; m += 2 * NGW2) {
                const int m2 = (m + NGW2 < M) ? m + NGW2 : m;
                const GAS f32x4* xa = (const GAS f32x4*)(xp + (size_t)m * D) + lane; const GAS f32x4* xb = (const GAS f32x4*)(xp + (size_t)m2 * D) + lane;
                f32x4 va[4], vb[4]; float sa = 0.f, sb = 0.f;
#pragma unroll
                for (int j = 0; j < 4; ++j) { va[j] = xa[64 * j]; vb[j] = xb[64 * j]; }
#pragma unroll
                for (int j = 0; j < 4; ++j) { sa += (va[j].x * va[j].x + va[j].y * va[j].y) + (va[j].z * va[j].z + va[j].w * va[j].w); sb += (vb[j].x * vb[j].x + vb[j].y * vb[j].y) + (vb[j].z * vb[j].z + vb[j].w * vb[j].w); }
                const float ra = 1.0f / sqrtf(wave_sum(sa) * (1.f / 1024.f) + EPS), rb = 1.0f / sqrtf(wave_sum(sb) * (1.f / 1024.f) + EPS);
                GAS unsigned long long* oa = (GAS unsigned long long*)(XN + (size_t)m * D) + lane; GAS unsigned long long* ob = (GAS unsigned long long*)(XN + (size_t)m2 * D) + lane;
#pragma unroll
                for (int j = 0; j < 4; ++j) {
                    oa[64 * j] = (unsigned long long)pk2(va[j].x * ra * gv[j].x, va[j].y * ra * gv[j].y) | ((unsigned long long)pk2(va[j].z * ra * gv[j].z, va[j].w * ra * gv[j].w) << 32);
                    ob[64 * j] = (unsigned long long)pk2(vb[j].x * rb * gv[j].x, vb[j].y * rb * gv[j].y) | ((unsigned long long)pk2(vb[j].z * rb * gv[j].z, vb[j].w * rb * gv[j].w) << 32); }
            }
        }
    }
    SEAM(0);

    if (IN(1)) for (int rep_ = 0; rep_ <= ((PROBE_REP_MASK >> 1) & 1); ++rep_) {
        pg8::Gemm g{XN, WT_in, D, D, D, 256}; pg8::StaticOrder S; S.init(M, NIN, G, bx);
        pg8::EpiIn E{Qb, Kb, Vb, SR, UH, SZG, SZS, LAb, b_gate};
        pg8::gemm_phase<pg8::EpiIn, pg8::StaticOrder, true>(lds, g, S, E, wave);
    }
    SEAM(1);

    if (IN(2)) {
        for (int rep_ = 0; rep_ <= ((PROBE_REP_MASK >> 2) & 1); ++rep_)
        { pg8::Gemm g{UH, MS, 384, 256, 256, 128}; pg8::GroupOrder S{G, bx};
          pg8::EpiE E{UH};
          pg8::gemm_phase<pg8::EpiE, pg8::GroupOrder, true>(lds, g, S, E, wave); }
        for (int rep_ = 0; rep_ <= ((PROBE_REP_MASK >> 11) & 1); ++rep_)
        { PHASE_IDS();
          const int u = vcu & 255, bh = u >> 3, seg = u & 7;
            if (seg < 7) {
                const int b = bh >> 2, h = bh & 3, mf = b * SEQ + seg * 512;
                f32x16 S[4];
#pragma unroll
                for (int kt = 0; kt < 4; ++kt)
#pragma unroll
                    for (int j = 0; j < 16; ++j) S[kt][j] = 0.f;
                float dsum = 0.f; gla::Pref pf;
                gla::prefetch<false>(pf, Qb, Kb, LAb, Vb, mf, h, tid);
                for (int c = 0; c < 8; ++c)
                    gla::chunk<false>(lds, Qb, Kb, LAb, Vb, SR, nullptr, OG, mf + 64 * c, c < 7 ? mf + 64 * (c + 1) : -1, h, S, pf, dsum, tid, wave, lane);
                float* ds = DS + (size_t)(bh * 7 + seg) * (16 * 2048);
#pragma unroll
                for (int kt = 0; kt < 4; ++kt)
#pragma unroll
                    for (int g4 = 0; g4 < 4; ++g4) *(GAS f32x4*)(ds + ((kt * 4 + g4) * 512 + tid) * 4) = (f32x4){S[kt][4 * g4], S[kt][4 * g4 + 1], S[kt][4 * g4 + 2], S[kt][4 * g4 + 3]};
                if (tid < 128) DD[(bh * 7 + seg) * 128 + tid] = dsum;
            } else if (wave < 2) {
                const int g = 2 * bh + wave, n = lane; float hr = 0.f, hi_ = 0.f;
                const bf16* m0p = MS + (size_t)(g * 128 + n) * 256; const bf16* m1p = MS + (size_t)(g * 128 + 64 + n) * 256;
                for (int kb = 0; kb < 32; ++kb) { const v4u a = *(const GAS v4u*)(m0p + 8 * kb), c4 = *(const GAS v4u*)(m1p + 8 * kb);
                    const float* up = UM + (kb >> 1) * D + g * SHG + (kb & 1) * 8;
                    const f32x4 u0 = *(const GAS f32x4*)up, u1 = *(const GAS f32x4*)(up + 4);
                    hr += (pg8::bflo(a.x) * u0[0] + pg8::bfhi(a.x) * u0[1]) + (pg8::bflo(a.y) * u0[2] + pg8::bfhi(a.y) * u0[3]) + (pg8::bflo(a.z) * u1[0] + pg8::bfhi(a.z) * u1[1]) + (pg8::bflo(a.w) * u1[2] + pg8::bfhi(a.w) * u1[3]);
                    hi_ += (pg8::bflo(c4.x) * u0[0] + pg8::bfhi(c4.x) * u0[1]) + (pg8::bflo(c4.y) * u0[2] + pg8::bfhi(c4.y) * u0[3]) + (pg8::bflo(c4.z) * u1[0] + pg8::bfhi(c4.z) * u1[1]) + (pg8::bflo(c4.w) * u1[2] + pg8::bfhi(c4.w) * u1[3]); }
                HM[g * 128 + n] = hr; HM[g * 128 + 64 + n] = hi_;
            }
        }
        __syncthreads();
    }
    SEAM(2);

    if (IN(3)) {
        for (int rep_ = 0; rep_ <= ((PROBE_REP_MASK >> 10) & 1); ++rep_)
        {
            PHASE_IDS();
            LAS bf16* EL = (LAS bf16*)lds;
#pragma unroll
            for (int pp = 0; pp < 2; ++pp) { const int p = (2 * vcu + pp) & 511, b = p >> 6, g = p & 63; const bf16* src = UH + (size_t)(g * 2048 + b * 256) * 384 + 256;
                v4u tmp[8];
#pragma unroll
                for (int it = 0; it < 8; ++it) { const int idx = tid + 512 * it, c = idx >> 4, pc = idx & 15; tmp[it] = *(const GAS v4u*)(src + (size_t)c * 384 + pc * 8); }
#pragma unroll
                for (int it = 0; it < 8; ++it) { const int idx = tid + 512 * it, c = idx >> 4, pc = idx & 15; *(LAS v4u*)(EL + (pp * 256 + c) * 128 + pc * 8) = tmp[it]; } }
            LDS_WAIT(); __syncthreads();
            if (wave < 2) {
                const int p = (2 * vcu + wave) & 511, g = p & 63, n = lane;
                float hr = HM[g * 128 + n], hi_ = HM[g * 128 + 64 + n];
                const float lr = L16[(g * SN + n) * 2], li = L16[(g * SN + n) * 2 + 1];
                LAS bf16* el = EL + wave * 256 * 128 + n;
#pragma unroll 8
                for (int c = 0; c < 256; ++c) { const float er = bf2f(el[c * 128]), ei = bf2f(el[c * 128 + 64]);
                    el[c * 128] = (bf16)f2bf(hr); el[c * 128 + 64] = (bf16)f2bf(hi_);
                    const float nr = lr * hr - li * hi_ + er, ni = lr * hi_ + li * hr + ei; hr = nr; hi_ = ni; }
            }
            LDS_WAIT(); __syncthreads();
            if (rep_ == ((PROBE_REP_MASK >> 10) & 1))
#pragma unroll
            for (int pp = 0; pp < 2; ++pp) { const int p = (2 * vcu + pp) & 511, b = p >> 6, g = p & 63; bf16* dst = UH + (size_t)(g * 2048 + b * 256) * 384 + 256;
                for (int idx = tid; idx < 256 * 16; idx += 512) { const int c = idx >> 4, pc = idx & 15; *(GAS v4u*)(dst + (size_t)c * 384 + pc * 8) = *(const LAS v4u*)(EL + (pp * 256 + c) * 128 + pc * 8); } }
            LDS_WAIT(); __syncthreads();
        }
        for (int rep_ = 0; rep_ <= ((PROBE_REP_MASK >> 3) & 1); ++rep_)
        { PHASE_IDS();
          const int u = vcu & 255, bh = u >> 3, seg = u & 7, b = bh >> 2, h = bh & 3, mf = b * SEQ + seg * 512;
            for (int i = tid; i < 64 * gla::PP / 2; i += 512) ((LAS unsigned*)(lds + gla::O_P))[i] = 0u;
            f32x16 S[4];
            gla::meta_state(lds, KM, VM, AL, w_gate_up, b_gate, h, S, tid, wave, lane);
            for (int j = 0; j < seg; ++j) {
                const float* ds = DS + (size_t)(bh * 7 + j) * (16 * 2048); const float* dd = DD + (bh * 7 + j) * 128;
#pragma unroll
                for (int kt = 0; kt < 4; ++kt)
#pragma unroll
                    for (int g4 = 0; g4 < 4; ++g4) { const f32x4 a = *(const GAS f32x4*)(ds + ((kt * 4 + g4) * 512 + tid) * 4), d4 = *(const GAS f32x4*)(dd + 32 * kt + 8 * g4 + 4 * (lane >> 5));
#pragma unroll
                        for (int e = 0; e < 4; ++e) S[kt][4 * g4 + e] = __expf(d4[e]) * S[kt][4 * g4 + e] + a[e]; }
            }
            float dsum = 0.f; gla::Pref pf; const float* gn_p = gla_norm_g;
            gla::prefetch<true>(pf, Qb, Kb, LAb, Vb, mf, h, tid);
            for (int c = 0; c < 8; ++c)
                gla::chunk<true>(lds, Qb, Kb, LAb, Vb, SR, gn_p, OG, mf + 64 * c, c < 7 ? mf + 64 * (c + 1) : -1, h, S, pf, dsum, tid, wave, lane);
            __syncthreads();
        }
    }
    SEAM(3);

    if (IN(4)) for (int rep_ = 0; rep_ <= ((PROBE_REP_MASK >> 4) & 1); ++rep_) {
        { pg8::Gemm g{UH, TZ, 384, 384, 384, 256}; pg8::GroupOrder S{G, bx}; pg8::EpiS E{GS};
          pg8::gemm_phase<pg8::EpiS, pg8::GroupOrder, true>(lds, g, S, E, wave); }
        { pg8::Gemm g{OG, WT_o, D, D, D, 256}; pg8::StaticOrder S; S.init(M, D, G, bx); pg8::EpiYG E{SZG, YG};
          pg8::gemm_phase<pg8::EpiYG, pg8::StaticOrder, true>(lds, g, S, E, wave); }
    }
    SEAM(4);

    if (IN(5)) for (int rep_ = 0; rep_ <= ((PROBE_REP_MASK >> 5) & 1); ++rep_) {
        pg8::Gemm g{GS, WT_glu, D, D, D, 256}; pg8::StaticOrder S; S.init(M, 2 * D, G, bx); pg8::EpiGlu E{YG, SZS, MIX, b_glu};
        pg8::gemm_phase<pg8::EpiGlu, pg8::StaticOrder, true>(lds, g, S, E, wave);
    }
    SEAM(5);

    if (IN(6)) for (int rep_ = 0; rep_ <= ((PROBE_REP_MASK >> 6) & 1); ++rep_) {
        pg8::Gemm g{MIX, WT_out, D, D, D, 256}; pg8::StaticOrder S; S.init(M, D, G, bx); pg8::EpiF32 E{T1, D};
        pg8::gemm_phase<pg8::EpiF32, pg8::StaticOrder, true>(lds, g, S, E, wave);
    }
    SEAM(6);

    if (IN(7)) for (int rep_ = 0; rep_ <= ((PROBE_REP_MASK >> 7) & 1); ++rep_) {
        PHASE_IDS();
        const float* xp = x_in; const float* gpost_p = g_mix_post; const float* gfpre_p = g_ffn_pre;
        for (int m = gw; m < M; m += NGW) {
            const GAS f32x4* tr = (const GAS f32x4*)(T1 + (size_t)m * D) + lane; const GAS f32x4* xr = (const GAS f32x4*)(xp + (size_t)m * D) + lane;
            const GAS f32x4* g1 = (const GAS f32x4*)gpost_p + lane; const GAS f32x4* g2 = (const GAS f32x4*)gfpre_p + lane;
            f32x4 v[4]; float s = 0.f;
#pragma unroll
            for (int j = 0; j < 4; ++j) { v[j] = tr[64 * j]; s += (v[j].x * v[j].x + v[j].y * v[j].y) + (v[j].z * v[j].z + v[j].w * v[j].w); }
            const float rs = 1.0f / sqrtf(wave_sum(s) * (1.f / 1024.f) + EPS); float s2 = 0.f;
#pragma unroll
            for (int j = 0; j < 4; ++j) { const f32x4 g = g1[64 * j], xv = xr[64 * j]; v[j] = (f32x4){xv.x + v[j].x * rs * g.x, xv.y + v[j].y * rs * g.y, xv.z + v[j].z * rs * g.z, xv.w + v[j].w * rs * g.w};
                s2 += (v[j].x * v[j].x + v[j].y * v[j].y) + (v[j].z * v[j].z + v[j].w * v[j].w);
                *((GAS f32x4*)(out + (size_t)m * D) + lane + 64 * j) = v[j]; }
            const float rs2 = 1.0f / sqrtf(wave_sum(s2) * (1.f / 1024.f) + EPS);
            GAS unsigned long long* o8 = (GAS unsigned long long*)(HN + (size_t)m * D) + lane;
#pragma unroll
            for (int j = 0; j < 4; ++j) { const f32x4 g = g2[64 * j];
                o8[64 * j] = (unsigned long long)pk2(v[j].x * rs2 * g.x, v[j].y * rs2 * g.y) | ((unsigned long long)pk2(v[j].z * rs2 * g.z, v[j].w * rs2 * g.w) << 32); }
        }
    }
    SEAM(7);

    if (IN(8)) for (int rep_ = 0; rep_ <= ((PROBE_REP_MASK >> 8) & 1); ++rep_) {
        pg8::Gemm g{HN, WT_ff1, D, D, D, 256}; pg8::StaticOrder S; S.init(M, FF, G, bx); pg8::EpiRelu2 E{F1, FF};
        pg8::gemm_phase<pg8::EpiRelu2, pg8::StaticOrder, true>(lds, g, S, E, wave);
    }
    SEAM(8);

    if (IN(9)) for (int rep_ = 0; rep_ <= ((PROBE_REP_MASK >> 9) & 1); ++rep_) {
        pg8::Gemm g{F1, WT_ff2, FF, FF, FF, 256}; pg8::StaticOrder S; S.init(M, D, G, bx); pg8::EpiF32 E{T2, D};
        pg8::gemm_phase<pg8::EpiF32, pg8::StaticOrder, true>(lds, g, S, E, wave);
    }
    SEAM(9);

    if (IN(10)) {
        PHASE_IDS();
        const float* gfpost_p = g_ffn_post;
        for (int m = gw; m < M; m += NGW) {
            const GAS f32x4* tr = (const GAS f32x4*)(T2 + (size_t)m * D) + lane; GAS f32x4* orow = (GAS f32x4*)(out + (size_t)m * D) + lane;
            const GAS f32x4* g1 = (const GAS f32x4*)gfpost_p + lane;
            f32x4 v[4]; float s = 0.f;
#pragma unroll
            for (int j = 0; j < 4; ++j) { v[j] = tr[64 * j]; s += (v[j].x * v[j].x + v[j].y * v[j].y) + (v[j].z * v[j].z + v[j].w * v[j].w); }
            const float rs = 1.0f / sqrtf(wave_sum(s) * (1.f / 1024.f) + EPS);
#pragma unroll
            for (int j = 0; j < 4; ++j) { const f32x4 g = g1[64 * j], hv = orow[64 * j];
                orow[64 * j] = (f32x4){hv.x + v[j].x * rs * g.x, hv.y + v[j].y * rs * g.y, hv.z + v[j].z * rs * g.z, hv.w + v[j].w * rs * g.w}; }
        }
    }
#undef IN
#undef SEAM
#undef x_in
#undef meta_tokens
#undef g_mix_pre
#undef w_in
#undef w_gate_up
#undef b_gate
#undef gla_norm_g
#undef w_o_gla
#undef a_re
#undef a_im
#undef log_step
#undef b_re
#undef b_im
#undef c_re
#undef c_im
#undef d_skip
#undef w_glu
#undef b_glu
#undef w_out
#undef g_mix_post
#undef g_ffn_pre
#undef w_ff1
#undef w_ff2
#undef g_ffn_post
}

extern "C" void kernel_launch(void* const* d_in, const int* in_sizes, int n_in, void* d_out, int out_size, void* d_ws, size_t ws_size, hipStream_t stream) {
    static int grid = 0;
    if (grid == 0) {
        if (n_in != 24 || in_sizes[0] != M * D || out_size != M * D || ws_size < WS_END) { fprintf(stderr, "kernel_launch: unexpected shapes (n_in %d, in0 %d, out %d, ws %zu)\n", n_in, n_in > 0 ? in_sizes[0] : -1, out_size, ws_size); grid = -1; return; }
        int dev = 0, cus = 0;
        if (hipGetDevice(&dev) != hipSuccess || hipDeviceGetAttribute(&cus, hipDeviceAttributeMultiprocessorCount, dev) != hipSuccess) { grid = -1; return; }
        if (hipFuncSetAttribute((const void*)fwd_kernel, hipFuncAttributeMaxDynamicSharedMemorySize, LDS_BYTES) != hipSuccess) { fprintf(stderr, "kernel_launch: hipFuncSetAttribute failed\n"); grid = -1; return; }
        int per_cu = 0;
        if (hipOccupancyMaxActiveBlocksPerMultiprocessor(&per_cu, (const void*)fwd_kernel, NWAVES * 64, LDS_BYTES) != hipSuccess || per_cu < 1) fprintf(stderr, "kernel_launch: occupancy query says %d\n", per_cu);
        (void)hipGetLastError();
        if (cus < 256) { fprintf(stderr, "kernel_launch: this kernel needs 256 CUs (one resident workgroup each), device has %d\n", cus); grid = -1; return; }
        grid = 256;
    }
    if (grid < 0) return;
    if (hipMemsetAsync((char*)d_ws + WS_CTL, 0, CTL_ZERO_BYTES, stream) != hipSuccess) return;
    Args a{};
    for (int i = 0; i < 24; ++i) a.in[i] = (const float*)d_in[i];
    a.out = (float*)d_out; a.ws = (unsigned char*)d_ws;
    if (N_LAUNCHES == 1) {
        a.ph_lo = 0; a.ph_hi = N_PHASES; a.li = 0;
        hipLaunchKernelGGL(fwd_kernel, dim3(grid), dim3(NWAVES * 64), LDS_BYTES, stream, a);
    } else {
        for (int li = 0; li < N_PHASES; ++li) { a.ph_lo = li; a.ph_hi = li + 1; a.li = li;
            hipLaunchKernelGGL(fwd_kernel, dim3(grid), dim3(NWAVES * 64), LDS_BYTES, stream, a); }
    }
}
```

Measured before the change: 1.639 ms.

## Restructure GS layout, fold GLA norm gain into W_o, and reschedule GLA MFMA loads

Several unrelated changes are bundled here. The GS intermediate switches to a group-planar layout, read by the GLU GEMM through a new AGROUP addressing mode, so the GELU epilogue's scattered stores become contiguous rows. The GLA norm gain is folded into the W_o weight transpose, removing per-element gain loads in the chunk epilogue. The GLA chunk preloads P, Q and K fragments to overlap LDS reads with MFMA, and moves the OT store earlier. The carry-state prologue precomputes exp of the decays into LDS and batches its global loads. Bf16 packing now uses compiler conversions instead of inline asm, and log1pf becomes __logf, which adds register pressure and a small accuracy risk.

```diff
diff --git a/kernel.hip b/kernel.hip
--- a/kernel.hip
+++ b/kernel.hip
@@ -40,11 +40,12 @@
     __host__ __device__ bool next(int i, Unit& u) const { const int L = i * G + c; if (L >= 512) return false; u.pm = L; u.pn = L >> 3; return true; }
 };
 
-__device__ __forceinline__ unsigned cvt_pk_bf16(float lo, float hi) { unsigned r; asm volatile("v_cvt_pk_bf16_f32 %0, %1, %2" : "=v"(r) : "v"(lo), "v"(hi)); return r; }
+typedef __bf16 bf16x2_t __attribute__((ext_vector_type(2)));
+__device__ __forceinline__ unsigned cvt_pk_bf16(float lo, float hi) { f32x2 v = {lo, hi}; bf16x2_t b = __builtin_convertvector(v, bf16x2_t); return __builtin_bit_cast(unsigned, b); }
 __device__ __forceinline__ float bflo(unsigned w) { return __uint_as_float(w << 16); }
 __device__ __forceinline__ float bfhi(unsigned w) { return __uint_as_float(w & 0xffff0000u); }
 __device__ __forceinline__ float sigmoidf_(float x) { return __builtin_amdgcn_rcpf(1.0f + __expf(-x)); }
-__device__ __forceinline__ float logsigf_(float x) { return fminf(x, 0.f) - log1pf(__expf(-fabsf(x))); }
+__device__ __forceinline__ float logsigf_(float x) { return fminf(x, 0.f) - __logf(1.0f + __expf(-fabsf(x))); }
 __device__ __forceinline__ float gelu_tanh(float x) { const float z = 0.7978845608028654f * (x + 0.044715f * x * x * x); return x * __builtin_amdgcn_rcpf(1.0f + __expf(-2.0f * z)); }
 __device__ __forceinline__ u32x4 pack8(const f32x4& a, const f32x4& b) { u32x4 w; w.x = cvt_pk_bf16(a[0], a[1]); w.y = cvt_pk_bf16(a[2], a[3]); w.z = cvt_pk_bf16(b[0], b[1]); w.w = cvt_pk_bf16(b[2], b[3]); return w; }
 
@@ -123,7 +124,7 @@
     bf16_t* GS;
     __device__ __forceinline__ void operator()(const f32x4 (&acc)[2][2][4][2], const Unit& u, int wr, int wc, int fr, int fq) const {
         const int g = u.pn; const int rg0 = (u.pm & 7) * BM + wr * 64 + fr;
-        bf16_t* base = GS + ((size_t)(rg0 * 16 + wc * 2 + (fq >> 1)) * 1024 + g * 16 + (fq & 1) * 8);
+        bf16_t* base = GS + ((size_t)g * (32768 * 16) + (size_t)rg0 * 256 + wc * 32 + fq * 8);
 #pragma unroll
         for (int ai = 0; ai < 2; ++ai)
 #pragma unroll
@@ -133,7 +134,7 @@
                     f32x4 v0 = acc[ai][bj][m][0], v1 = acc[ai][bj][m][1];
 #pragma unroll
                     for (int j = 0; j < 4; ++j) { v0[j] = gelu_tanh(v0[j]); v1[j] = gelu_tanh(v1[j]); }
-                    *(u32x4*)(base + (size_t)(ai * HALF + m * 16) * 16384 + bj * 8192) = pack8(v0, v1); }
+                    *(u32x4*)(base + (size_t)(ai * HALF + m * 16) * 256 + bj * HALF) = pack8(v0, v1); }
                 asm volatile("" ::: "memory"); }
     }
 };
@@ -189,7 +190,8 @@
     }
 };
 
-template <class Epi, class Sched, bool ALIGN_EPI>
+constexpr size_t AGROUP_PLANE = (size_t)32768 * 32;
+template <class Epi, class Sched, bool ALIGN_EPI, bool AGROUP = false>
 __device__ __forceinline__ void gemm_phase(PG8_LAS unsigned char* lds, const Gemm g, const Sched& S, const Epi& E, const int wid  ) {
     int lane_ = (int)__builtin_amdgcn_mbcnt_hi(~0u, __builtin_amdgcn_mbcnt_lo(~0u, 0u)); asm volatile("" : "+v"(lane_));
     const int lane = lane_, tid = wid * 64 + lane, wr = wid >> 2, wc = wid & 3, fr = lane & 15, fq = lane >> 4;
@@ -197,9 +199,9 @@
     unsigned voffA[2], voffB[2];
 #pragma unroll
     for (int i = 0; i < 2; ++i) { int R, C; stage_rc(tid * 16 + i * 8192, R, C); const int Rb = Epi::PERM ? ((R & ~31) + perm32(R & 31)) : R;
-        voffA[i] = (unsigned)(R * g.lda + C) * 2u; voffB[i] = (unsigned)(Rb * g.ldb + C) * 2u; }
-    const size_t kstep = (size_t)(BK * 2);
-    const size_t hstepA = (size_t)HALF * g.lda * 2, hstepB = (size_t)HALF * g.ldb * 2;
+        voffA[i] = AGROUP ? (unsigned)((C >> 4) * (unsigned)AGROUP_PLANE + R * 32 + (C & 15) * 2) : (unsigned)(R * g.lda + C) * 2u; voffB[i] = (unsigned)(Rb * g.ldb + C) * 2u; }
+    const size_t kstepB = (size_t)(BK * 2), kstepA = AGROUP ? 4 * AGROUP_PLANE : (size_t)(BK * 2);
+    const size_t hstepA = AGROUP ? (size_t)HALF * 32 : (size_t)HALF * g.lda * 2, hstepB = (size_t)HALF * g.ldb * 2;
     const size_t tstepA = 2 * hstepA, tstepB = (size_t)g.tstepB_rows * g.ldb * 2;
     const unsigned ldsw = (unsigned)wid * 1024u;
     const int aoff = lds_byte(wr * 64 + fr, fq * 8), boff = lds_byte(wc * 32 + fr, fq * 8);
@@ -231,16 +233,16 @@
     PG8_STAGE(PG8_SB(0, 0), cB, voffB); PG8_STAGE(PG8_SB(0, 1), cB + hstepB, voffB); PG8_STAGE(PG8_SA(0, 0), cA, voffA); PG8_STAGE(PG8_SA(0, 1), cA + hstepA, voffA);
     if (wr == 1) PG8_BAR;
     PG8_WAIT_V(2); PG8_BAR;
-    PG8_STAGE(PG8_SB(1, 0), cB + kstep, voffB); PG8_STAGE(PG8_SA(1, 0), cA + kstep, voffA); PG8_STAGE(PG8_SB(1, 1), cB + hstepB + kstep, voffB);
+    PG8_STAGE(PG8_SB(1, 0), cB + kstepB, voffB); PG8_STAGE(PG8_SA(1, 0), cA + kstepA, voffA); PG8_STAGE(PG8_SB(1, 1), cB + hstepB + kstepB, voffB);
     PG8_WAIT_V(6); PG8_BAR;
     for (;;) {
         const bool has_next = S.next(ui + 1, nxt);
         const char* nA = has_next ? (const char*)g.A + (size_t)nxt.pm * tstepA : cA; const char* nB = has_next ? (const char*)g.Bt + (size_t)nxt.pn * tstepB : cB;
         for (int t = 0; t < nt; t += 2) {
             const bool last = (t == nt - 2);
-            const char* a1 = cA + (size_t)(t + 1) * kstep;
-            const char* a2 = last ? nA : cA + (size_t)(t + 2) * kstep; const char* b2 = last ? nB : cB + (size_t)(t + 2) * kstep;
-            const char* a3 = a2 + kstep; const char* b3 = b2 + kstep;
+            const char* a1 = cA + (size_t)(t + 1) * kstepA;
+            const char* a2 = last ? nA : cA + (size_t)(t + 2) * kstepA; const char* b2 = last ? nB : cB + (size_t)(t + 2) * kstepB;
+            const char* a3 = a2 + kstepA; const char* b3 = b2 + kstepB;
             PG8_LDB(B0, 0, 0); PG8_LDB(B1, 0, 1); PG8_SCHED; PG8_LDA(At, 0, 0); PG8_STAGE(PG8_SA(1, 1), a1 + hstepA, voffA);
             PG8_WAIT_V(8); PG8_WAIT_L(0); PG8_BAR; PG8_MMA(0, 0, At, B0); PG8_MMA(0, 1, At, B1); PG8_BAR; PG8_SCHED;
             PG8_LDA(At, 0, 1); PG8_STAGE(PG8_SB(0, 0), b2, voffB); PG8_STAGE(PG8_SB(0, 1), b2 + hstepB, voffB); PG8_STAGE(PG8_SA(0, 0), a2, voffA);
@@ -403,8 +405,12 @@
     return v;
 }
 
-__device__ __forceinline__ void p0_transpose_item(const float* W, int ldw, int src_col0, int K, bf16* WT, int dst_row0, LAS float* scr, int kb, int lane) {
+__device__ __forceinline__ void p0_transpose_item(const float* W, int ldw, int src_col0, int K, bf16* WT, int dst_row0, LAS float* scr, int kb, int lane, const float* kscale = nullptr) {
     const int k0 = 64 * kb;
+    if (kscale) {
+#pragma unroll 16
+        for (int i = 0; i < 32; ++i) { const int kk = 2 * i + (lane >> 5); scr[kk * 33 + (lane & 31)] = W[(size_t)(k0 + kk) * ldw + src_col0 + (lane & 31)] * kscale[k0 + kk]; }
+    } else
 #pragma unroll 16
     for (int i = 0; i < 32; ++i) { const int kk = 2 * i + (lane >> 5); scr[kk * 33 + (lane & 31)] = W[(size_t)(k0 + kk) * ldw + src_col0 + (lane & 31)]; }
     LDS_WAIT(); asm volatile("" ::: "memory");
@@ -430,6 +436,9 @@
 __device__ __forceinline__ cpx cmul(cpx a, cpx b) { return cpx{a.r * b.r - a.i * b.i, a.r * b.i + a.i * b.r}; }
 
 namespace gla {
+typedef float f32x2_t __attribute__((ext_vector_type(2))); typedef __bf16 bf16x2_t __attribute__((ext_vector_type(2)));
+__device__ __forceinline__ unsigned pk2h(float lo, float hi) { f32x2_t v = {lo, hi}; bf16x2_t b = __builtin_convertvector(v, bf16x2_t); return __builtin_bit_cast(unsigned, b); }
+__device__ __forceinline__ bf16 f2bfh(float f) { return (bf16)pk2h(f, 0.f); }
 typedef short s16x4 __attribute__((ext_vector_type(4)));
 typedef short v4i16_t __attribute__((ext_vector_type(4)));
 constexpr int QP = 136, XP = 160, VP = 288, PP = 72, OP = 264;
@@ -462,7 +471,8 @@
 template <bool WANT_O>
 __device__ __forceinline__ void chunk(LAS unsigned char* lds, const bf16* __restrict__ Qg, const bf16* __restrict__ Kg, const bf16* __restrict__ LAg, const bf16* __restrict__ Vg,
                                       const bf16* __restrict__ SRg, const float* __restrict__ gn, bf16* __restrict__ OG, int m0, int m0n, int h, f32x16 (&S)[4], Pref& pf, float& dsum,
-                                      int tid, int wid, int lane) {
+                                      int tid_in, int wid, int lane_in) {
+    int tid = tid_in; asm volatile("" : "+v"(tid));
     LAS bf16* QE = (LAS bf16*)(lds + O_QE); LAS float* Bm = (LAS float*)(lds + O_B); LAS bf16* OT = (LAS bf16*)(lds + O_B); LAS bf16* KI = (LAS bf16*)(lds + O_KI);
     LAS bf16* KX = (LAS bf16*)(lds + O_KX); LAS bf16* Vs = (LAS bf16*)(lds + O_V); LAS bf16* P = (LAS bf16*)(lds + O_P);
     LAS float* DKs = (LAS float*)(lds + O_DK); LAS float* TOT = (LAS float*)(lds + O_TOT);
@@ -495,13 +505,13 @@
         const v4u kw = pf.k[i];
         const float k0 = pg8::bflo(kw.x) * r[0], k1 = pg8::bfhi(kw.x) * r[1], k2 = pg8::bflo(kw.y) * r[2], k3 = pg8::bfhi(kw.y) * r[3];
         const float k4 = pg8::bflo(kw.z) * r[4], k5 = pg8::bfhi(kw.z) * r[5], k6 = pg8::bflo(kw.w) * r[6], k7 = pg8::bfhi(kw.w) * r[7];
-        const unsigned w0 = pk2(k0, k1), w1 = pk2(k2, k3), w2 = pk2(k4, k5), w3 = pk2(k6, k7);
+        const unsigned w0 = pk2h(k0, k1), w1 = pk2h(k2, k3), w2 = pk2h(k4, k5), w3 = pk2h(k6, k7);
         *(LAS v4u*)(KX + t * XP + kblk) = (v4u){w0, w1, w2, w3};
         if (WANT_O) {
             *(LAS v2u*)(KI + t * QP + p0) = (v2u){w0, w1}; *(LAS v2u*)(KI + t * QP + p1) = (v2u){w2, w3};
             const v4u qw = pf.q[i];
-            const unsigned q0 = pk2(pg8::bflo(qw.x) * e[0], pg8::bfhi(qw.x) * e[1]), q1 = pk2(pg8::bflo(qw.y) * e[2], pg8::bfhi(qw.y) * e[3]);
-            const unsigned q2 = pk2(pg8::bflo(qw.z) * e[4], pg8::bfhi(qw.z) * e[5]), q3 = pk2(pg8::bflo(qw.w) * e[6], pg8::bfhi(qw.w) * e[7]);
+            const unsigned q0 = pk2h(pg8::bflo(qw.x) * e[0], pg8::bfhi(qw.x) * e[1]), q1 = pk2h(pg8::bflo(qw.y) * e[2], pg8::bfhi(qw.y) * e[3]);
+            const unsigned q2 = pk2h(pg8::bflo(qw.z) * e[4], pg8::bfhi(qw.z) * e[5]), q3 = pk2h(pg8::bflo(qw.w) * e[6], pg8::bfhi(qw.w) * e[7]);
             *(LAS v2u*)(QE + t * QP + p0) = (v2u){q0, q1}; *(LAS v2u*)(QE + t * QP + p1) = (v2u){q2, q3};
         } }
       if (tid < 16) { const f32x4 l0 = *(const LAS f32x4*)(Bm + 63 * 128 + 8 * tid), l1 = *(const LAS f32x4*)(Bm + 63 * 128 + 8 * tid + 4);
@@ -509,6 +519,7 @@
         *(LAS f32x4*)(DKs + 8 * tid + 4) = (f32x4){__expf(l1[0]), __expf(l1[1]), __expf(l1[2]), __expf(l1[3])}; } }
     if (m0n >= 0) prefetch_kq<WANT_O>(pf, Qg, Kg, m0n, h, tid);
     LDS_WAIT(); __builtin_amdgcn_s_barrier(); asm volatile("" ::: "memory");
+    int lane = lane_in; asm volatile("" : "+v"(lane));
     const int fr = lane & 15, fq = lane >> 4, r = lane & 31, hh = lane >> 5, v0 = 32 * wid;
     const int trq = (lane & 15) >> 2, trp = lane & 3, blk = (lane >> 4) & 1;
     v4u sw[4];
@@ -532,7 +543,7 @@
                 }
                 const int s = 16 * si + fr;
 #pragma unroll
-                for (int rg = 0; rg < 4; ++rg) { const int t = 16 * ti + 4 * fq + rg; P[t * PP + s] = (bf16)f2bf(s <= t ? acc[rg] : 0.f); }
+                for (int rg = 0; rg < 4; ++rg) { const int t = 16 * ti + 4 * fq + rg; P[t * PP + s] = f2bfh(s <= t ? acc[rg] : 0.f); }
             }
         }
         LDS_WAIT(); __builtin_amdgcn_s_barrier(); asm volatile("" ::: "memory");
@@ -543,50 +554,78 @@
       for (int ks = 0; ks < 4; ++ks) vf[ks] = cat8(tr4(vb + (16 * ks) * (VP * 2)), tr4(vb + (16 * ks + 4) * (VP * 2))); }
     f32x16 o[2];
     if (WANT_O) {
-#pragma unroll
-        for (int tt = 0; tt < 2; ++tt) {
+        bf16x8 pa[6], qa[2][2];
+        pa[0] = *(const LAS bf16x8*)(P + (r) * PP + 8 * hh); pa[1] = *(const LAS bf16x8*)(P + (r) * PP + 16 + 8 * hh);
+#pragma unroll
+        for (int ks = 0; ks < 4; ++ks) pa[2 + ks] = *(const LAS bf16x8*)(P + (32 + r) * PP + 16 * ks + 8 * hh);
+#pragma unroll
+        for (int s2 = 0; s2 < 2; ++s2)
+#pragma unroll
+            for (int tt = 0; tt < 2; ++tt) qa[s2][tt] = *(const LAS bf16x8*)(QE + (32 * tt + r) * QP + 16 * s2 + 8 * hh);
+#pragma unroll
+        for (int tt = 0; tt < 2; ++tt)
 #pragma unroll
             for (int j = 0; j < 16; ++j) o[tt][j] = 0.f;
-#pragma unroll
-            for (int ks = 0; ks < 4; ++ks) if (tt == 1 || ks < 2) {
-                const bf16x8 a = *(const LAS bf16x8*)(P + (32 * tt + r) * PP + 16 * ks + 8 * hh);
-                o[tt] = __builtin_amdgcn_mfma_f32_32x32x16_bf16(a, vf[ks], o[tt], 0, 0, 0);
+        o[0] = __builtin_amdgcn_mfma_f32_32x32x16_bf16(pa[0], vf[0], o[0], 0, 0, 0);
+        o[1] = __builtin_amdgcn_mfma_f32_32x32x16_bf16(pa[2], vf[0], o[1], 0, 0, 0);
+        o[0] = __builtin_amdgcn_mfma_f32_32x32x16_bf16(pa[1], vf[1], o[0], 0, 0, 0);
+        o[1] = __builtin_amdgcn_mfma_f32_32x32x16_bf16(pa[3], vf[1], o[1], 0, 0, 0);
+        o[1] = __builtin_amdgcn_mfma_f32_32x32x16_bf16(pa[4], vf[2], o[1], 0, 0, 0);
+        o[1] = __builtin_amdgcn_mfma_f32_32x32x16_bf16(pa[5], vf[3], o[1], 0, 0, 0);
+#pragma unroll
+        for (int kt = 0; kt < 4; ++kt) {
+            bf16x8 qn[2][2];
+            if (kt < 3) {
+#pragma unroll
+                for (int s2 = 0; s2 < 2; ++s2)
+#pragma unroll
+                    for (int tt = 0; tt < 2; ++tt) qn[s2][tt] = *(const LAS bf16x8*)(QE + (32 * tt + r) * QP + 32 * (kt + 1) + 16 * s2 + 8 * hh);
             }
-        }
-#pragma unroll
-        for (int kt = 0; kt < 4; ++kt)
 #pragma unroll
             for (int s2 = 0; s2 < 2; ++s2) {
-                v4u bw; bw.x = pk2(S[kt][8 * s2 + 0], S[kt][8 * s2 + 1]); bw.y = pk2(S[kt][8 * s2 + 2], S[kt][8 * s2 + 3]);
-                bw.z = pk2(S[kt][8 * s2 + 4], S[kt][8 * s2 + 5]); bw.w = pk2(S[kt][8 * s2 + 6], S[kt][8 * s2 + 7]);
+                v4u bw; bw.x = pk2h(S[kt][8 * s2 + 0], S[kt][8 * s2 + 1]); bw.y = pk2h(S[kt][8 * s2 + 2], S[kt][8 * s2 + 3]);
+                bw.z = pk2h(S[kt][8 * s2 + 4], S[kt][8 * s2 + 5]); bw.w = pk2h(S[kt][8 * s2 + 6], S[kt][8 * s2 + 7]);
                 const bf16x8 bfr = __builtin_bit_cast(bf16x8, bw);
-#pragma unroll
-                for (int tt = 0; tt < 2; ++tt) {
-                    const bf16x8 a = *(const LAS bf16x8*)(QE + (32 * tt + r) * QP + 32 * kt + 16 * s2 + 8 * hh);
-                    o[tt] = __builtin_amdgcn_mfma_f32_32x32x16_bf16(a, bfr, o[tt], 0, 0, 0);
-                }
+                o[0] = __builtin_amdgcn_mfma_f32_32x32x16_bf16(qa[s2][0], bfr, o[0], 0, 0, 0);
+                o[1] = __builtin_amdgcn_mfma_f32_32x32x16_bf16(qa[s2][1], bfr, o[1], 0, 0, 0);
             }
+            if (kt < 3) {
+#pragma unroll
+                for (int s2 = 0; s2 < 2; ++s2)
+#pragma unroll
+                    for (int tt = 0; tt < 2; ++tt) qa[s2][tt] = qn[s2][tt];
+            }
+        }
+#pragma unroll
+        for (int tt = 0; tt < 2; ++tt)
+#pragma unroll
+            for (int j = 0; j < 16; ++j) OT[(32 * tt + (j & 3) + 8 * (j >> 2) + 4 * hh) * OP + v0 + r] = f2bfh(o[tt][j]);
     }
     { const LAS unsigned char* kb = (const LAS unsigned char*)KX + (8 * hh + trq) * (XP * 2) + (16 * blk + 4 * trp) * 2;
 #pragma unroll
-      for (int kt = 0; kt < 4; ++kt) {
+      for (int kp = 0; kp < 2; ++kp) {
+        bf16x8 ka[2][4];
+#pragma unroll
+        for (int q2 = 0; q2 < 2; ++q2)
+#pragma unroll
+            for (int ks = 0; ks < 4; ++ks) ka[q2][ks] = cat8(tr4(kb + (16 * ks) * (XP * 2) + 64 * (2 * kp + q2)), tr4(kb + (16 * ks + 4) * (XP * 2) + 64 * (2 * kp + q2)));
 #pragma unroll
         for (int ks = 0; ks < 4; ++ks) {
-            const bf16x8 a = cat8(tr4(kb + (16 * ks) * (XP * 2) + 64 * kt), tr4(kb + (16 * ks + 4) * (XP * 2) + 64 * kt));
-            S[kt] = __builtin_amdgcn_mfma_f32_32x32x16_bf16(a, vf[ks], S[kt], 0, 0, 0);
-        }
-#pragma unroll
-        for (int g4 = 0; g4 < 4; ++g4) { const f32x4 d4 = *(const LAS f32x4*)(DKs + 32 * kt + 8 * g4 + 4 * hh);
-#pragma unroll
-            for (int e = 0; e < 4; ++e) S[kt][4 * g4 + e] *= d4[e]; }
+            S[2 * kp] = __builtin_amdgcn_mfma_f32_32x32x16_bf16(ka[0][ks], vf[ks], S[2 * kp], 0, 0, 0);
+            S[2 * kp + 1] = __builtin_amdgcn_mfma_f32_32x32x16_bf16(ka[1][ks], vf[ks], S[2 * kp + 1], 0, 0, 0);
+        }
+#pragma unroll
+        for (int q2 = 0; q2 < 2; ++q2)
+#pragma unroll
+            for (int g4 = 0; g4 < 4; ++g4) { const f32x4 d4 = *(const LAS f32x4*)(DKs + 32 * (2 * kp + q2) + 8 * g4 + 4 * hh);
+#pragma unroll
+                for (int e = 0; e < 4; ++e) S[2 * kp + q2][4 * g4 + e] *= d4[e]; }
       } }
     if (WANT_O) {
-#pragma unroll
-        for (int tt = 0; tt < 2; ++tt)
-#pragma unroll
-            for (int j = 0; j < 16; ++j) OT[(32 * tt + (j & 3) + 8 * (j >> 2) + 4 * hh) * OP + v0 + r] = (bf16)f2bf(o[tt][j]);
         LDS_WAIT(); __builtin_amdgcn_s_barrier(); asm volatile("" ::: "memory");
-        const int t = tid >> 3, part = tid & 7;
+        int te = tid; asm volatile("" : "+v"(te));
+        const int t = te >> 3, part = te & 7;
+        const size_t gbase2 = (size_t)(m0 + t) * GVAL + h * DVH + part * 8;
         v4u ow[4]; float q = 0.f;
 #pragma unroll
         for (int j = 0; j < 4; ++j) ow[j] = *(const LAS v4u*)(OT + t * OP + part * 8 + 64 * j);
@@ -596,13 +635,13 @@
         q += __shfl_xor(q, 1); q += __shfl_xor(q, 2); q += __shfl_xor(q, 4);
         const float rs = 1.0f / sqrtf(q * (1.f / 256.f) + EPS);
 #pragma unroll
-        for (int j = 0; j < 4; ++j) { const f32x4 g0 = *(const GAS f32x4*)(gn + h * DVH + part * 8 + 64 * j), g1 = *(const GAS f32x4*)(gn + h * DVH + part * 8 + 64 * j + 4);
+        for (int j = 0; j < 4; ++j) {
             v4u w;
-            w.x = pk2(pg8::bflo(ow[j].x) * rs * g0[0] * pg8::bflo(sw[j].x), pg8::bfhi(ow[j].x) * rs * g0[1] * pg8::bfhi(sw[j].x));
-            w.y = pk2(pg8::bflo(ow[j].y) * rs * g0[2] * pg8::bflo(sw[j].y), pg8::bfhi(ow[j].y) * rs * g0[3] * pg8::bfhi(sw[j].y));
-            w.z = pk2(pg8::bflo(ow[j].z) * rs * g1[0] * pg8::bflo(sw[j].z), pg8::bfhi(ow[j].z) * rs * g1[1] * pg8::bfhi(sw[j].z));
-            w.w = pk2(pg8::bflo(ow[j].w) * rs * g1[2] * pg8::bflo(sw[j].w), pg8::bfhi(ow[j].w) * rs * g1[3] * pg8::bfhi(sw[j].w));
-            *(GAS v4u*)(OG + gbase + 64 * j) = w; }
+            w.x = pk2h(pg8::bflo(ow[j].x) * rs * pg8::bflo(sw[j].x), pg8::bfhi(ow[j].x) * rs * pg8::bfhi(sw[j].x));
+            w.y = pk2h(pg8::bflo(ow[j].y) * rs * pg8::bflo(sw[j].y), pg8::bfhi(ow[j].y) * rs * pg8::bfhi(sw[j].y));
+            w.z = pk2h(pg8::bflo(ow[j].z) * rs * pg8::bflo(sw[j].z), pg8::bfhi(ow[j].z) * rs * pg8::bfhi(sw[j].z));
+            w.w = pk2h(pg8::bflo(ow[j].w) * rs * pg8::bflo(sw[j].w), pg8::bfhi(ow[j].w) * rs * pg8::bfhi(sw[j].w));
+            *(GAS v4u*)(OG + gbase2 + 64 * j) = w; }
     }
 }
 
@@ -616,8 +655,12 @@
         for (int rr = 0; rr < RANK; ++rr) z += AL[s * RANK + rr] * wgu[rr * GKEY + h * DKH + kc];
         LM[s * 128 + kc] = pg8::logsigf_(z) * 0.0625f; }
     LDS_WAIT(); __syncthreads();
-    if (part == 0) { float suf = 0.f;
-        for (int s = 15; s >= 0; --s) { KS[s * 128 + kc] = KM[s * GKEY + h * DKH + kc] * __expf(suf); suf += LM[s * 128 + kc]; } }
+    if (part == 0) { float km[16], lm[16];
+#pragma unroll
+        for (int s = 0; s < 16; ++s) { km[s] = KM[s * GKEY + h * DKH + kc]; lm[s] = LM[s * 128 + kc]; }
+        float suf = 0.f;
+#pragma unroll
+        for (int s = 15; s >= 0; --s) { KS[s * 128 + kc] = km[s] * __expf(suf); suf += lm[s]; } }
     LDS_WAIT(); __syncthreads();
     const int r = lane & 31, hh = lane >> 5, v0 = 32 * wid;
     float vm[16];
@@ -802,11 +845,11 @@
             *(GAS v4u*)(WT_in + (size_t)(6144 + n) * D + 8 * kb) = (v4u){pk2(o8[0], o8[1]), pk2(o8[2], o8[3]), pk2(o8[4], o8[5]), pk2(o8[6], o8[7])};
         }
         {
-            const float* w_in_p = w_in; const float* w_o_p = w_o_gla; const float* w_glu_p = w_glu; const float* w_out_p = w_out; const float* w_ff1_p = w_ff1; const float* w_ff2_p = w_ff2;
+            const float* w_in_p = w_in; const float* w_o_p = w_o_gla; const float* w_glu_p = w_glu; const float* w_out_p = w_out; const float* w_ff1_p = w_ff1; const float* w_ff2_p = w_ff2; const float* gn_p0 = gla_norm_g;
             for (int it = gw; it < I_T; it += NGW) {
                 int r = it;
                 if (r < I_IN) { const int rb = r >> 4, kb = r & 15, d0 = 32 * rb; p0_transpose_item(w_in_p, IN_W, d0 < 3072 ? d0 : d0 + 16, D, WT_in, d0, scr, kb, lane); continue; } r -= I_IN;
-                if (r < I_O) { const int rb = r >> 4, kb = r & 15; p0_transpose_item(w_o_p, D, 32 * rb, GVAL, WT_o, 32 * rb, scr, kb, lane); continue; } r -= I_O;
+                if (r < I_O) { const int rb = r >> 4, kb = r & 15; p0_transpose_item(w_o_p, D, 32 * rb, GVAL, WT_o, 32 * rb, scr, kb, lane, gn_p0); continue; } r -= I_O;
                 if (r < I_GLU) { const int rb = r >> 4, kb = r & 15, d0 = 32 * rb, pn = d0 >> 8, wi = d0 & 255;
                     p0_transpose_item(w_glu_p, 2 * D, wi < 128 ? 128 * pn + wi : 1024 + 128 * pn + (wi - 128), D, WT_glu, d0, scr, kb, lane); continue; } r -= I_GLU;
                 if (r < I_OUT) { const int rb = r >> 4, kb = r & 15; p0_transpose_item(w_out_p, D, 32 * rb, D, WT_out, 32 * rb, scr, kb, lane); continue; } r -= I_OUT;
@@ -924,14 +967,22 @@
             for (int i = tid; i < 64 * gla::PP / 2; i += 512) ((LAS unsigned*)(lds + gla::O_P))[i] = 0u;
             f32x16 S[4];
             gla::meta_state(lds, KM, VM, AL, w_gate_up, b_gate, h, S, tid, wave, lane);
-            for (int j = 0; j < seg; ++j) {
-                const float* ds = DS + (size_t)(bh * 7 + j) * (16 * 2048); const float* dd = DD + (bh * 7 + j) * 128;
-#pragma unroll
-                for (int kt = 0; kt < 4; ++kt)
-#pragma unroll
-                    for (int g4 = 0; g4 < 4; ++g4) { const f32x4 a = *(const GAS f32x4*)(ds + ((kt * 4 + g4) * 512 + tid) * 4), d4 = *(const GAS f32x4*)(dd + 32 * kt + 8 * g4 + 4 * (lane >> 5));
-#pragma unroll
-                        for (int e = 0; e < 4; ++e) S[kt][4 * g4 + e] = __expf(d4[e]) * S[kt][4 * g4 + e] + a[e]; }
+            if (seg > 0) {
+                LAS float* EDL = (LAS float*)(lds + gla::O_B);
+                for (int i = tid; i < seg * 128; i += 512) EDL[i] = __expf(DD[bh * 7 * 128 + i]);
+                LDS_WAIT(); __syncthreads();
+#pragma unroll 1
+                for (int j = 0; j < seg; ++j) {
+                    const float* ds = DS + (size_t)(bh * 7 + j) * (16 * 2048) + tid * 4;
+                    f32x4 ca[16];
+#pragma unroll
+                    for (int q = 0; q < 16; ++q) ca[q] = *(const GAS f32x4*)(ds + q * 2048);
+#pragma unroll
+                    for (int q = 0; q < 16; ++q) { const f32x4 d4 = *(const LAS f32x4*)(EDL + j * 128 + 32 * (q >> 2) + 8 * (q & 3) + 4 * (lane >> 5));
+#pragma unroll
+                        for (int e = 0; e < 4; ++e) S[q >> 2][4 * (q & 3) + e] = d4[e] * S[q >> 2][4 * (q & 3) + e] + ca[q][e]; }
+                }
+                __syncthreads();
             }
             float dsum = 0.f; gla::Pref pf; const float* gn_p = gla_norm_g;
             gla::prefetch<true>(pf, Qb, Kb, LAb, Vb, mf, h, tid);
@@ -942,9 +993,11 @@
     }
     SEAM(3);
 
-    if (IN(4)) for (int rep_ = 0; rep_ <= ((PROBE_REP_MASK >> 4) & 1); ++rep_) {
+    if (IN(4)) {
+        for (int rep_ = 0; rep_ <= ((PROBE_REP_MASK >> 4) & 1); ++rep_)
         { pg8::Gemm g{UH, TZ, 384, 384, 384, 256}; pg8::GroupOrder S{G, bx}; pg8::EpiS E{GS};
           pg8::gemm_phase<pg8::EpiS, pg8::GroupOrder, true>(lds, g, S, E, wave); }
+        for (int rep_ = 0; rep_ <= ((PROBE_REP_MASK >> 12) & 1); ++rep_)
         { pg8::Gemm g{OG, WT_o, D, D, D, 256}; pg8::StaticOrder S; S.init(M, D, G, bx); pg8::EpiYG E{SZG, YG};
           pg8::gemm_phase<pg8::EpiYG, pg8::StaticOrder, true>(lds, g, S, E, wave); }
     }
@@ -952,7 +1005,7 @@
 
     if (IN(5)) for (int rep_ = 0; rep_ <= ((PROBE_REP_MASK >> 5) & 1); ++rep_) {
         pg8::Gemm g{GS, WT_glu, D, D, D, 256}; pg8::StaticOrder S; S.init(M, 2 * D, G, bx); pg8::EpiGlu E{YG, SZS, MIX, b_glu};
-        pg8::gemm_phase<pg8::EpiGlu, pg8::StaticOrder, true>(lds, g, S, E, wave);
+        pg8::gemm_phase<pg8::EpiGlu, pg8::StaticOrder, true, true>(lds, g, S, E, wave);
     }
     SEAM(5);
 
```

Result: faster. 1.576 ms (-3.8%).
